# Performance work log

Measured on AMD Instinct MI355X. Metric: run time of the kernel, lower is better.

The kernel has to match this reference:

```python
"""Hybrid parallel-head-group backbone for a flow-matching generator over latent tokens.

Two trunk layers; each layer = adaLN-modulated RMSNorm -> ONE combined input projection whose
columns are split among three parallel head groups (multi-head latent attention with a
decoupled 2-D axial rotary key, FNet-style 2-D Fourier mixing, short gated depthwise conv),
per-group RMSNorm, concatenation, ONE output projection, gated residual; then an adaLN-modulated
gated ConvFFN (depthwise width-3 conv on the gate branch). Context tokens form an un-noised
prefix processed by the same weights, modulated by c_ctx, reading only context tokens.

Inputs : x (BATCH, SEQ, D_MODEL), c (BATCH, D_MODEL), ctx (BATCH, CTX_LEN, D_MODEL), c_ctx (D_MODEL,)
         plus per-layer parameters stacked on a leading DEPTH axis.
Output : latent stream (BATCH, SEQ, D_MODEL).
"""
import jax, jax.numpy as jnp
from jax import lax

D_MODEL = 1024
BATCH = 8
SEQ = 2048
DEPTH = 2

CTX_LEN = 256
GRID_W = 64
MLA_HEADS = 4
QK_NOPE = 128
QK_ROPE = 64
V_DIM = 128
Q_LORA = 384
KV_LORA = 256
MLA_W = MLA_HEADS * V_DIM
FNET_GROUPS = 4
FNET_W = 256
CONV_W = 256
D_MIX = MLA_W + FNET_W + CONV_W
MLA_IN = Q_LORA + KV_LORA + QK_ROPE
D_IN = MLA_IN + FNET_W + 3 * CONV_W
D_FF = 2816
ROPE_THETA = 10000.0
Q_BLOCK = 128
EPS = 1e-6
SM_SCALE = (QK_NOPE + QK_ROPE) ** -0.5


def rmsnorm(x, g):
    xf = x.astype(jnp.float32)
    y = xf * lax.rsqrt(jnp.mean(xf * xf, axis=-1, keepdims=True) + EPS)
    return (y * g.astype(jnp.float32)).astype(x.dtype)


def modulate(h, shift, scale):
    return h * (1 + scale) + shift


def dwconv3(x, w, b):
    xp = jnp.pad(x, ((0, 0), (1, 1), (0, 0)))
    return xp[:, :-2] * w[0] + xp[:, 1:-1] * w[1] + xp[:, 2:] * w[2] + b


def axial_rope_tables(n_tokens):
    rows = n_tokens // GRID_W
    r = jnp.repeat(jnp.arange(rows), GRID_W).astype(jnp.float32)
    cidx = jnp.tile(jnp.arange(GRID_W), rows).astype(jnp.float32)
    half = QK_ROPE // 2
    inv = ROPE_THETA ** (-jnp.arange(0, half, 2, dtype=jnp.float32) / half)
    ang = jnp.stack([r[:, None] * inv, cidx[:, None] * inv], axis=1)
    return jnp.cos(ang), jnp.sin(ang)


def apply_axial_rope(x, cos, sin):
    shp = x.shape
    xf = x.astype(jnp.float32).reshape(shp[:-1] + (2, 2, QK_ROPE // 4))
    x1, x2 = xf[..., 0, :], xf[..., 1, :]
    out = jnp.stack([x1 * cos - x2 * sin, x1 * sin + x2 * cos], axis=-2)
    return out.reshape(shp).astype(x.dtype)


def mla_project(p, w_uq, q_norm_g, w_ukv, kv_norm_g, rope):
    cq = rmsnorm(p[..., :Q_LORA], q_norm_g)
    ckv = rmsnorm(p[..., Q_LORA:Q_LORA + KV_LORA], kv_norm_g)
    k_rope = p[..., Q_LORA + KV_LORA:]
    q = jnp.einsum('blr,rhd->blhd', cq, w_uq)
    kv = jnp.einsum('blr,rhd->blhd', ckv, w_ukv)
    q_nope, q_rope = q[..., :QK_NOPE], q[..., QK_NOPE:]
    k_nope, v = kv[..., :QK_NOPE], kv[..., QK_NOPE:]
    if rope is not None:
        cos, sin = rope
        q_rope = apply_axial_rope(q_rope, cos[:, None], sin[:, None])
        k_rope = apply_axial_rope(k_rope, cos, sin)
    return q_nope, q_rope, k_nope, k_rope, v


def mla_attend(q_n, q_r, k_n, k_r, v):
    s = (jnp.einsum('bqhd,bkhd->bhqk', q_n, k_n)
         + jnp.einsum('bqhr,bkr->bhqk', q_r, k_r)).astype(jnp.float32) * SM_SCALE
    p = jax.nn.softmax(s, axis=-1).astype(v.dtype)
    return jnp.einsum('bhqk,bkhd->bqhd', p, v)


def mla_attend_blocked(q_n, q_r, k_n, k_r, v):
    B, L, H, _ = q_n.shape
    nb = L // Q_BLOCK
    qn_b = jnp.moveaxis(q_n.reshape(B, nb, Q_BLOCK, H, QK_NOPE), 1, 0)
    qr_b = jnp.moveaxis(q_r.reshape(B, nb, Q_BLOCK, H, QK_ROPE), 1, 0)
    out = lax.map(lambda qs: mla_attend(qs[0], qs[1], k_n, k_r, v), (qn_b, qr_b))
    return jnp.moveaxis(out, 0, 1).reshape(B, L, H * V_DIM)


def fourier_mix(u):
    B, L, _ = u.shape
    ug = u.astype(jnp.float32).reshape(B, L, FNET_GROUPS, FNET_W // FNET_GROUPS)
    y = jnp.fft.fft2(ug, axes=(1, 3), norm='ortho').real
    return y.reshape(B, L, FNET_W).astype(u.dtype)


def short_gated_conv(p, w, b):
    bg, cg, xv = p[..., :CONV_W], p[..., CONV_W:2 * CONV_W], p[..., 2 * CONV_W:]
    return bg * dwconv3(cg * xv, w, b)


def merge_groups(att, p_rest, sconv_w, sconv_b, out_norm_g, w_out):
    y_f = fourier_mix(p_rest[..., :FNET_W])
    y_c = short_gated_conv(p_rest[..., FNET_W:], sconv_w, sconv_b)
    y = jnp.concatenate([rmsnorm(att, out_norm_g[:MLA_W]),
                         rmsnorm(y_f, out_norm_g[MLA_W:MLA_W + FNET_W]),
                         rmsnorm(y_c, out_norm_g[MLA_W + FNET_W:])], axis=-1)
    return y @ w_out


def conv_ffn(x, shift, scale, g, w_up, cw, cb, w_down):
    h = modulate(rmsnorm(x, g), shift, scale)
    u = h @ w_up
    gate = dwconv3(u[..., :D_FF], cw, cb)
    return (jax.nn.silu(gate) * u[..., D_FF:]) @ w_down


def setup_inputs(seed: int = 0) -> dict:
    key = jax.random.key(seed)
    ks = jax.random.split(key, 24)
    f32 = jnp.float32
    nrm = lambda k, shp, s: jax.random.normal(k, shp, f32) * s
    L = DEPTH
    return {
        "x": nrm(ks[0], (BATCH, SEQ, D_MODEL), 1.0),
        "c": nrm(ks[1], (BATCH, D_MODEL), 1.0),
        "ctx": nrm(ks[2], (BATCH, CTX_LEN, D_MODEL), 1.0),
        "c_ctx": nrm(ks[3], (D_MODEL,), 1.0),
        "ada_w": nrm(ks[4], (L, D_MODEL, 6 * D_MODEL), D_MODEL ** -0.5),
        "ada_b": nrm(ks[5], (L, 6 * D_MODEL), 0.02),
        "norm1_g": 1.0 + nrm(ks[6], (L, D_MODEL), 0.02),
        "w_in": nrm(ks[7], (L, D_MODEL, D_IN), D_MODEL ** -0.5),
        "q_norm_g": 1.0 + nrm(ks[8], (L, Q_LORA), 0.02),
        "kv_norm_g": 1.0 + nrm(ks[9], (L, KV_LORA), 0.02),
        "w_uq": nrm(ks[10], (L, Q_LORA, MLA_HEADS, QK_NOPE + QK_ROPE), Q_LORA ** -0.5),
        "w_ukv": nrm(ks[11], (L, KV_LORA, MLA_HEADS, QK_NOPE + V_DIM), KV_LORA ** -0.5),
        "sconv_w": nrm(ks[12], (L, 3, CONV_W), 3 ** -0.5),
        "sconv_b": nrm(ks[13], (L, CONV_W), 0.02),
        "out_norm_g": 1.0 + nrm(ks[14], (L, D_MIX), 0.02),
        "w_out": nrm(ks[15], (L, D_MIX, D_MODEL), D_MIX ** -0.5),
        "norm2_g": 1.0 + nrm(ks[16], (L, D_MODEL), 0.02),
        "w_up": nrm(ks[17], (L, D_MODEL, 2 * D_FF), D_MODEL ** -0.5),
        "ffconv_w": nrm(ks[18], (L, 3, D_FF), 3 ** -0.5),
        "ffconv_b": nrm(ks[19], (L, D_FF), 0.02),
        "w_down": nrm(ks[20], (L, D_FF, D_MODEL), D_FF ** -0.5),
        "final_g": 1.0 + nrm(ks[21], (D_MODEL,), 0.02),
    }


def reference(x, c, ctx, c_ctx, ada_w, ada_b, norm1_g, w_in, q_norm_g, kv_norm_g, w_uq, w_ukv,
              sconv_w, sconv_b, out_norm_g, w_out, norm2_g, w_up, ffconv_w, ffconv_b, w_down,
              final_g):
    B, S, _ = x.shape
    rope = axial_rope_tables(S)
    x_lat, x_ctx = x, ctx
    for l in range(DEPTH):
        last = l == DEPTH - 1
        mod_l = (jax.nn.silu(c) @ ada_w[l] + ada_b[l])[:, None, :]
        mod_c = (jax.nn.silu(c_ctx) @ ada_w[l] + ada_b[l])[None, None, :]
        sh1, sc1, ga1, sh2, sc2, ga2 = jnp.split(mod_l, 6, axis=-1)
        csh1, csc1, cga1, csh2, csc2, cga2 = jnp.split(mod_c, 6, axis=-1)

        p_lat = modulate(rmsnorm(x_lat, norm1_g[l]), sh1, sc1) @ w_in[l]
        p_ctx = modulate(rmsnorm(x_ctx, norm1_g[l]), csh1, csc1) @ w_in[l]
        ql_n, ql_r, kl_n, kl_r, vl = mla_project(p_lat[..., :MLA_IN], w_uq[l], q_norm_g[l],
                                                 w_ukv[l], kv_norm_g[l], rope)
        qc_n, qc_r, kc_n, kc_r, vc = mla_project(p_ctx[..., :MLA_IN], w_uq[l], q_norm_g[l],
                                                 w_ukv[l], kv_norm_g[l], None)
        k_n = jnp.concatenate([kc_n, kl_n], axis=1)
        k_r = jnp.concatenate([kc_r, kl_r], axis=1)
        v = jnp.concatenate([vc, vl], axis=1)
        att_lat = mla_attend_blocked(ql_n, ql_r, k_n, k_r, v)
        y_lat = merge_groups(att_lat, p_lat[..., MLA_IN:], sconv_w[l], sconv_b[l],
                             out_norm_g[l], w_out[l])
        x_lat_new = x_lat + ga1 * y_lat
        if not last:
            att_ctx = mla_attend(qc_n, qc_r, kc_n, kc_r, vc).reshape(B, -1, MLA_W)
            y_ctx = merge_groups(att_ctx, p_ctx[..., MLA_IN:], sconv_w[l], sconv_b[l],
                                 out_norm_g[l], w_out[l])
            x_ctx = x_ctx + cga1 * y_ctx
        x_lat = x_lat_new

        x_lat = x_lat + ga2 * conv_ffn(x_lat, sh2, sc2, norm2_g[l], w_up[l], ffconv_w[l],
                                       ffconv_b[l], w_down[l])
        if not last:
            x_ctx = x_ctx + cga2 * conv_ffn(x_ctx, csh2, csc2, norm2_g[l], w_up[l], ffconv_w[l],
                                            ffconv_b[l], w_down[l])
    return rmsnorm(x_lat, final_g)
```

## Files before the change

### kernel.hip

```cpp
#include <hip/hip_runtime.h>
#include <hip/hip_bf16.h>
#include <cstdio>
#include <cstdint>
#include <cmath>
namespace pg8 {
#define PG8_LAS __attribute__((address_space(3)))
typedef unsigned short bf16_t;
typedef short bf16x8 __attribute__((ext_vector_type(8)));
typedef float f32x4 __attribute__((ext_vector_type(4)));
typedef float f32x2 __attribute__((ext_vector_type(2)));
typedef unsigned u32x4 __attribute__((ext_vector_type(4)));
typedef unsigned u32x2 __attribute__((ext_vector_type(2)));
constexpr int BM = 256, BK = 64, HALF = 128, HTB = HALF * BK * 2  , STAGE_BYTES = 8 * HTB, NXCD = 8, WGM = 8;

__host__ __device__ __forceinline__ int lds_byte(int r, int c) { const int st = (r >> 4) * 2 + (c >> 5), rr = r & 15, cc = c & 31, ob = rr * 64 + cc * 2; return st * 1024 + (ob ^ (((ob >> 9) & 1) << 5)); }
__host__ __device__ __forceinline__ void stage_rc(int b, int& R, int& C) { const int st = b / 1024, sb = b % 1024, swz = sb ^ (((sb >> 9) & 1) << 5); R = (st >> 1) * 16 + swz / 64; C = (st & 1) * 32 + (swz % 64) / 2; }
__host__ __device__ __forceinline__ int perm32(int rho) { const int n = rho >> 4, i = rho & 15; return 8 * (i >> 2) + 4 * n + (i & 3); }

struct Unit { int pm, pn, arow, kofs, nt; };
struct Gemm { const bf16_t* A; const bf16_t* Bt; int nM, nN, K, lda; };

struct StaticOrder {
    int nM, nN, nwg, G, c, ntk;
    __device__ __forceinline__ void init(int nM_, int nN_, int G_, int c_, int K_) { nM = nM_; nN = nN_; nwg = nM * nN; G = G_; c = c_; ntk = K_ / BK; }
    __device__ __forceinline__ bool next_mn(int i, int& pm, int& pn) const {
        const long L = (long)i * G + c; if (L >= nwg) return false;
        int wgid = (int)L; { const int q = nwg / NXCD, r = nwg % NXCD, xcd = wgid % NXCD, off = wgid / NXCD; wgid = (xcd < r ? xcd * (q + 1) : r * (q + 1) + (xcd - r) * q) + off; }
        const int nig = WGM * nN, gid = wgid / nig, fm = gid * WGM, gsz = (nM - fm) < WGM ? (nM - fm) : WGM;
        pm = fm + ((wgid % nig) % gsz); pn = (wgid % nig) / gsz; return true;
    }
    typedef Unit UnitT;
    __device__ __forceinline__ bool next(int i, Unit& u) const { if (!next_mn(i, u.pm, u.pn)) return false; u.arow = u.pm * BM; u.kofs = 0; u.nt = ntk; return true; }
};

__device__ __forceinline__ unsigned cvt_pk_bf16(float lo, float hi) { unsigned r; asm volatile("v_cvt_pk_bf16_f32 %0, %1, %2" : "=v"(r) : "v"(lo), "v"(hi)); return r; }

template <class Epi, class Sched>
__device__ __forceinline__ void gemm_phase(PG8_LAS unsigned char* lds, const Gemm g, const Sched& S, const Epi& E) {
    int tid = threadIdx.x; asm volatile("" : "+v"(tid));
    const int wid = __builtin_amdgcn_readfirstlane(tid >> 6), lane = tid & 63, wr = wid >> 2, wc = wid & 3, fr = lane & 15, fq = lane >> 4;
    const int K = g.K, lda = g.lda;
    unsigned voffA[2], voffB[2];
#pragma unroll
    for (int i = 0; i < 2; ++i) { int R, C; stage_rc(tid * 16 + i * 8192, R, C); const int Rb = Epi::PERM ? ((R & ~31) + perm32(R & 31)) : R;
        voffA[i] = (unsigned)(R * lda + C) * 2u; voffB[i] = (unsigned)(Rb * K + C) * 2u; }
    const size_t kstep = (size_t)(BK * 2);
    const size_t hstepA = (size_t)HALF * lda * 2, hstepB = (size_t)HALF * K * 2;
    const size_t tstepB = 2 * hstepB;
    const unsigned ldsw = (unsigned)wid * 1024u;
    const int aoff = lds_byte(wr * 64 + fr, fq * 8), boff = lds_byte(wc * 32 + fr, fq * 8);
#define PG8_SA(b, h) (((b) * 2 + (h)) * HTB)
#define PG8_SB(b, h) ((4 + (b) * 2 + (h)) * HTB)
#define PG8_STAGE(bufoff, gbase, voff) do { _Pragma("unroll") for (int _i = 0; _i < 2; ++_i) \
        __builtin_amdgcn_global_load_lds((const unsigned*)((const char*)(gbase) + (voff)[_i]), (PG8_LAS unsigned*)(lds + (bufoff) + ldsw + _i * 8192), 16, 0, 0); } while (0)
#define PG8_LDA(dst, b, h) do { _Pragma("unroll") for (int m = 0; m < 4; ++m) _Pragma("unroll") for (int k = 0; k < 2; ++k) dst[m][k] = *(const PG8_LAS bf16x8*)(lds + PG8_SA(b, h) + aoff + m * 2048 + k * 1024); } while (0)
#define PG8_LDB(dst, b, h) do { _Pragma("unroll") for (int n = 0; n < 2; ++n) _Pragma("unroll") for (int k = 0; k < 2; ++k) dst[n][k] = *(const PG8_LAS bf16x8*)(lds + PG8_SB(b, h) + boff + n * 2048 + k * 1024); } while (0)
#define PG8_MMA(ai, bj, At, Bt) do { __builtin_amdgcn_s_setprio(1); _Pragma("unroll") for (int m = 0; m < 4; ++m) _Pragma("unroll") for (int n = 0; n < 2; ++n) _Pragma("unroll") for (int k = 0; k < 2; ++k) \
        acc[ai][bj][m][n] = __builtin_amdgcn_mfma_f32_16x16x32_bf16(Bt[n][k], At[m][k], acc[ai][bj][m][n], 0, 0, 0); __builtin_amdgcn_s_setprio(0); } while (0)
#define PG8_WAIT_V(n) asm volatile("s_waitcnt vmcnt(" #n ")" ::: "memory")
#define PG8_WAIT_L(n) asm volatile("s_waitcnt lgkmcnt(" #n ")" ::: "memory")
#define PG8_BAR __builtin_amdgcn_s_barrier()
#define PG8_SCHED __builtin_amdgcn_sched_barrier(0)
    typename Sched::UnitT cur, nxt; int ui = 0;
    if (!S.next(0, cur)) return;
    f32x4 acc[2][2][4][2];
#pragma unroll
    for (int a = 0; a < 2; ++a)
#pragma unroll
        for (int b = 0; b < 2; ++b)
#pragma unroll
            for (int m = 0; m < 4; ++m)
#pragma unroll
                for (int n = 0; n < 2; ++n) acc[a][b][m][n] = (f32x4){0.f, 0.f, 0.f, 0.f};
    bf16x8 At[4][2], B0[2][2], B1[2][2];
    const char* cA = (const char*)g.A + (ptrdiff_t)cur.arow * (ptrdiff_t)(lda * 2) + cur.kofs * 2; const char* cB = (const char*)g.Bt + (size_t)cur.pn * tstepB + cur.kofs * 2;
    PG8_STAGE(PG8_SB(0, 0), cB, voffB); PG8_STAGE(PG8_SB(0, 1), cB + hstepB, voffB); PG8_STAGE(PG8_SA(0, 0), cA, voffA); PG8_STAGE(PG8_SA(0, 1), cA + hstepA, voffA);
    if (wr == 1) PG8_BAR;
    PG8_WAIT_V(2); PG8_BAR;
    PG8_STAGE(PG8_SB(1, 0), cB + kstep, voffB); PG8_STAGE(PG8_SA(1, 0), cA + kstep, voffA); PG8_STAGE(PG8_SB(1, 1), cB + hstepB + kstep, voffB);
    PG8_WAIT_V(6); PG8_BAR;
    for (;;) {
        const bool has_next = S.next(ui + 1, nxt);
        const char* nA = has_next ? (const char*)g.A + (ptrdiff_t)nxt.arow * (ptrdiff_t)(lda * 2) + nxt.kofs * 2 : cA; const char* nB = has_next ? (const char*)g.Bt + (size_t)nxt.pn * tstepB + nxt.kofs * 2 : cB;
        const int nt = cur.nt;
        for (int t = 0; t < nt; t += 2) {
            const bool last = (t == nt - 2);
            const char* a1 = cA + (size_t)(t + 1) * kstep;
            const char* a2 = last ? nA : cA + (size_t)(t + 2) * kstep; const char* b2 = last ? nB : cB + (size_t)(t + 2) * kstep;
            const char* a3 = a2 + kstep; const char* b3 = b2 + kstep;
            PG8_LDB(B0, 0, 0); PG8_LDB(B1, 0, 1); PG8_SCHED; PG8_LDA(At, 0, 0); PG8_STAGE(PG8_SA(1, 1), a1 + hstepA, voffA);
            PG8_WAIT_V(8); PG8_WAIT_L(0); PG8_BAR; PG8_MMA(0, 0, At, B0); PG8_MMA(0, 1, At, B1); PG8_BAR; PG8_SCHED;
            PG8_LDA(At, 0, 1); PG8_STAGE(PG8_SB(0, 0), b2, voffB); PG8_STAGE(PG8_SB(0, 1), b2 + hstepB, voffB); PG8_STAGE(PG8_SA(0, 0), a2, voffA);
            PG8_WAIT_V(8); PG8_WAIT_L(0); PG8_BAR; PG8_MMA(1, 0, At, B0); PG8_MMA(1, 1, At, B1); PG8_BAR; PG8_SCHED;
            PG8_LDB(B0, 1, 0); PG8_LDB(B1, 1, 1); PG8_SCHED; PG8_LDA(At, 1, 0); PG8_STAGE(PG8_SA(0, 1), a2 + hstepA, voffA);
            PG8_WAIT_V(8); PG8_WAIT_L(0); PG8_BAR; PG8_MMA(0, 0, At, B0); PG8_MMA(0, 1, At, B1); PG8_BAR; PG8_SCHED;
            PG8_LDA(At, 1, 1); PG8_STAGE(PG8_SB(1, 0), b3, voffB); PG8_STAGE(PG8_SB(1, 1), b3 + hstepB, voffB); PG8_STAGE(PG8_SA(1, 0), a3, voffA);
            PG8_WAIT_V(8); PG8_WAIT_L(0); PG8_BAR; PG8_MMA(1, 0, At, B0); PG8_MMA(1, 1, At, B1); PG8_BAR; PG8_SCHED;
        }
        if (wr == 0) PG8_BAR;
        E(acc, cur, wr, wc, fr, fq);
        if (!has_next) break;
#pragma unroll
        for (int a = 0; a < 2; ++a)
#pragma unroll
            for (int b = 0; b < 2; ++b)
#pragma unroll
                for (int m = 0; m < 4; ++m)
#pragma unroll
                    for (int n = 0; n < 2; ++n) acc[a][b][m][n] = (f32x4){0.f, 0.f, 0.f, 0.f};
        cur = nxt; cA = nA; cB = nB; ++ui;
        if (wr == 1) PG8_BAR;
    }
    PG8_WAIT_V(0);
    PG8_BAR;
#undef PG8_SA
#undef PG8_SB
#undef PG8_STAGE
#undef PG8_LDA
#undef PG8_LDB
#undef PG8_MMA
#undef PG8_WAIT_V
#undef PG8_WAIT_L
#undef PG8_BAR
#undef PG8_SCHED
}
}
namespace pg8 {
constexpr float RMS_EPS = 1e-6f;
template <class T> __device__ __forceinline__ T gld(const void* base, unsigned boff) { return *(const T*)((const char*)base + boff); }
template <class T> __device__ __forceinline__ void gst(void* base, unsigned boff, T v) { *(T*)((char*)base + boff) = v; }

struct EpiWin {
    static constexpr bool PERM = true;
    bf16_t* O; int ldc; float* ssq;
    const float* ssx; const float* pb;
    __device__ __forceinline__ void operator()(const f32x4 (&acc)[2][2][4][2], const Unit& u, int wr, int wc, int fr_in, int fq_in) const {
        int t_ = threadIdx.x; asm volatile("" : "+v"(t_)); const int fr = t_ & 15, fq = (t_ >> 4) & 3; (void)fr_in; (void)fq_in;
        const int row0 = u.pm * BM + wr * 64 + fr; const int col0 = u.pn * BM + wc * 32 + 8 * fq;
        const bool fused = ssx != nullptr;
        f32x4 bv[2][2];
#pragma unroll
        for (int bj = 0; bj < 2; ++bj)
#pragma unroll
            for (int n = 0; n < 2; ++n) bv[bj][n] = fused ? gld<f32x4>(pb, (unsigned)((u.pm < 64 ? (u.pm >> 3) : 8) * 2048 + col0 + bj * HALF + 4 * n) * 4u) : (f32x4){0.f, 0.f, 0.f, 0.f};
#pragma unroll
        for (int ai = 0; ai < 2; ++ai)
#pragma unroll
            for (int m = 0; m < 4; ++m) { const int row = row0 + ai * HALF + m * 16; const unsigned ob = ((unsigned)row * (unsigned)ldc + (unsigned)col0) * 2u;
                float rs = 1.0f;
                if (fused) { const f32x4 s4 = gld<f32x4>(ssx, ((unsigned)row * 16u + 4u * fq) * 4u); float ss = (s4[0] + s4[1]) + (s4[2] + s4[3]); ss += __shfl_xor(ss, 16); ss += __shfl_xor(ss, 32);
                    rs = __builtin_amdgcn_rsqf(ss * (1.0f / 1024.0f) + RMS_EPS); }
#pragma unroll
                for (int bj = 0; bj < 2; ++bj) { const f32x4 v0 = acc[ai][bj][m][0] * rs + bv[bj][0], v1 = acc[ai][bj][m][1] * rs + bv[bj][1];
                    u32x4 w; w.x = cvt_pk_bf16(v0[0], v0[1]); w.y = cvt_pk_bf16(v0[2], v0[3]); w.z = cvt_pk_bf16(v1[0], v1[1]); w.w = cvt_pk_bf16(v1[2], v1[3]);
                    gst<u32x4>(O, ob + bj * HALF * 2, w);
                    const int hf = 2 * u.pn + bj;
                    if (hf < 5) {
                        float s = (v0[0] * v0[0] + v0[1] * v0[1]) + (v0[2] * v0[2] + v0[3] * v0[3]) + (v1[0] * v1[0] + v1[1] * v1[1]) + (v1[2] * v1[2] + v1[3] * v1[3]);
                        s += __shfl_xor(s, 16); s += __shfl_xor(s, 32);
                        if (fq == 0) gst<float>(ssq, ((unsigned)row * 20u + hf * 4 + wc) * 4u, s);
                    } }
                if (m & 1) asm volatile("" ::: "memory"); }
    }
};

struct EpiFold {
    static constexpr bool PERM = true;
    bf16_t* WinT; unsigned lstride;
    __device__ __forceinline__ void operator()(const f32x4 (&acc)[2][2][4][2], const Unit& u, int wr, int wc, int fr_in, int fq_in) const {
        int t_ = threadIdx.x; asm volatile("" : "+v"(t_)); const int fr = t_ & 15, fq = (t_ >> 4) & 3; (void)fr_in; (void)fq_in;
        bf16_t* O = WinT + (size_t)(u.pn >> 2) * lstride;
        const int row0 = 768 + u.pm * BM + wr * 64 + fr; const int col0 = (u.pn & 3) * BM + wc * 32 + 8 * fq;
#pragma unroll
        for (int ai = 0; ai < 2; ++ai)
#pragma unroll
            for (int m = 0; m < 4; ++m) { const unsigned ob = ((unsigned)(row0 + ai * HALF + m * 16) * 1024u + (unsigned)col0) * 2u;
#pragma unroll
                for (int bj = 0; bj < 2; ++bj) { const f32x4 v0 = acc[ai][bj][m][0], v1 = acc[ai][bj][m][1];
                    u32x4 w; w.x = cvt_pk_bf16(v0[0], v0[1]); w.y = cvt_pk_bf16(v0[2], v0[3]); w.z = cvt_pk_bf16(v1[0], v1[1]); w.w = cvt_pk_bf16(v1[2], v1[3]);
                    gst<u32x4>(O, ob + bj * HALF * 2, w); } }
    }
};

struct EpiQ {
    static constexpr bool PERM = false;
    bf16_t* Q; const float* ssq; const float* ropec; const float* ropes;
    __device__ __forceinline__ void operator()(const f32x4 (&acc)[2][2][4][2], const Unit& u, int wr, int wc, int fr_in, int fq_in) const {
        int t_ = threadIdx.x; asm volatile("" : "+v"(t_)); const int fr = t_ & 15, fq = (t_ >> 4) & 3; (void)fr_in; (void)fq_in;
        const int row0 = u.pm * BM + wr * 64 + fr; const bool lat = u.pm < 64;
#pragma unroll
        for (int ai = 0; ai < 2; ++ai)
#pragma unroll
            for (int m = 0; m < 4; ++m) { const int row = row0 + ai * HALF + m * 16;
                const unsigned sb = ((unsigned)row * 20u + 3u * fq) * 4u; float ss = (gld<float>(ssq, sb) + gld<float>(ssq, sb + 4)) + gld<float>(ssq, sb + 8);
                ss += __shfl_xor(ss, 16); ss += __shfl_xor(ss, 32);
                const float rs = __builtin_amdgcn_rsqf(ss * (1.0f / 384.0f) + RMS_EPS);
                const int t = row & 2047;
#pragma unroll
                for (int bj = 0; bj < 2; ++bj) { const int gcol = u.pn * BM + bj * HALF + wc * 32;
                    const int w = gcol % 192; f32x4 x1 = acc[ai][bj][m][0] * rs, x2 = acc[ai][bj][m][1] * rs;
                    if (lat && w >= 128) { const int pos = (w >= 160) ? (t & 63) : (t >> 6);
                        const unsigned rb = (unsigned)(pos * 16 + 4 * fq) * 4u; const f32x4 c = gld<f32x4>(ropec, rb), s = gld<f32x4>(ropes, rb);
                        const f32x4 y1 = x1 * c - x2 * s, y2 = x1 * s + x2 * c; x1 = y1; x2 = y2; }
                    const unsigned qb = ((unsigned)row * 768u + (unsigned)(gcol + 4 * fq)) * 2u;
                    u32x2 a; a.x = cvt_pk_bf16(x1[0], x1[1]); a.y = cvt_pk_bf16(x1[2], x1[3]); gst<u32x2>(Q, qb, a);
                    u32x2 b; b.x = cvt_pk_bf16(x2[0], x2[1]); b.y = cvt_pk_bf16(x2[2], x2[3]); gst<u32x2>(Q, qb + 32, b); }
                if (m & 1) asm volatile("" ::: "memory"); }
    }
};

struct EpiKV {
    static constexpr bool PERM = true;
    bf16_t* Kb; bf16_t* Vb; const float* ssq;
    __device__ __forceinline__ void operator()(const f32x4 (&acc)[2][2][4][2], const Unit& u, int wr, int wc, int fr_in, int fq_in) const {
        int t_ = threadIdx.x; asm volatile("" : "+v"(t_)); const int fr = t_ & 15, fq = (t_ >> 4) & 3; (void)fr_in; (void)fq_in;
        const int row0 = u.pm * BM + wr * 64 + fr; const int cw = wc * 32 + 8 * fq;
#pragma unroll
        for (int ai = 0; ai < 2; ++ai)
#pragma unroll
            for (int m = 0; m < 4; ++m) { const int row = row0 + ai * HALF + m * 16;
                const unsigned sb = ((unsigned)row * 20u + 12u + 2u * fq) * 4u; float ss = gld<float>(ssq, sb) + gld<float>(ssq, sb + 4);
                ss += __shfl_xor(ss, 16); ss += __shfl_xor(ss, 32);
                const float rs = __builtin_amdgcn_rsqf(ss * (1.0f / 256.0f) + RMS_EPS);
#pragma unroll
                for (int bj = 0; bj < 2; ++bj) { const f32x4 v0 = acc[ai][bj][m][0] * rs, v1 = acc[ai][bj][m][1] * rs;
                    u32x4 w; w.x = cvt_pk_bf16(v0[0], v0[1]); w.y = cvt_pk_bf16(v0[2], v0[3]); w.z = cvt_pk_bf16(v1[0], v1[1]); w.w = cvt_pk_bf16(v1[2], v1[3]);
                    if (bj == 0) gst<u32x4>(Kb, ((unsigned)row * 768u + (unsigned)(192 * u.pn + cw)) * 2u, w);
                    else gst<u32x4>(Vb, ((unsigned)row * 512u + (unsigned)(128 * u.pn + cw)) * 2u, w); }
                if (m & 1) asm volatile("" ::: "memory"); }
    }
};

struct EpiFnet {
    static constexpr bool PERM = true;
    bf16_t* Y; int rowbase, seqlen; float scale; unsigned slice_stride;
    __device__ __forceinline__ void operator()(const f32x4 (&acc)[2][2][4][2], const Unit& u, int wr, int wc, int fr_in, int fq_in) const {
        int t_ = threadIdx.x; asm volatile("" : "+v"(t_)); const int fr = t_ & 15, fq = (t_ >> 4) & 3; (void)fr_in; (void)fq_in;
        const int k0 = u.pm * BM + wr * 64 + fr; const int cw = wc * 32 + 8 * fq;
        bf16_t* Yb = Y + (size_t)(u.kofs >> 10) * slice_stride;
#pragma unroll
        for (int ai = 0; ai < 2; ++ai)
#pragma unroll
            for (int m = 0; m < 4; ++m) { const int row = rowbase + u.pn * seqlen + k0 + ai * HALF + m * 16; const unsigned yb = ((unsigned)row * 256u + (unsigned)cw) * 2u;
#pragma unroll
                for (int bj = 0; bj < 2; ++bj) { const f32x4 v0 = acc[ai][bj][m][0] * scale, v1 = acc[ai][bj][m][1] * scale;
                    u32x4 w; w.x = cvt_pk_bf16(v0[0], v0[1]); w.y = cvt_pk_bf16(v0[2], v0[3]); w.z = cvt_pk_bf16(v1[0], v1[1]); w.w = cvt_pk_bf16(v1[2], v1[3]);
                    gst<u32x4>(Yb, yb + bj * HALF * 2, w); } }
    }
};

struct EpiRes {
    static constexpr bool PERM = true;
    const bf16_t* base_lat; const bf16_t* base_ctx; bf16_t* out_lat; bf16_t* out_ctx; const float* mod; int gofs;
    bf16_t* xs; float* ssx; const float* ng; const float* scmod; int scofs;
    float gmul;
    __device__ __forceinline__ void operator()(const f32x4 (&acc)[2][2][4][2], const Unit& u, int wr, int wc, int fr_in, int fq_in) const {
        int t_ = threadIdx.x; asm volatile("" : "+v"(t_)); const int fr = t_ & 15, fq = (t_ >> 4) & 3; (void)fr_in; (void)fq_in;
        const bool lat = u.pm < 64; const int r = lat ? (u.pm >> 3) : 8;
        const bf16_t* base = lat ? base_lat : base_ctx; bf16_t* out = lat ? out_lat : out_ctx;
        const float* gate = mod + r * 6144 + gofs;
        const int row0 = (lat ? u.pm : u.pm - 64) * BM + wr * 64 + fr; const int col0 = u.pn * BM + wc * 32 + 8 * fq;
        const int grow0 = u.pm * BM + wr * 64 + fr;
        const bool prod = xs != nullptr;
        f32x4 gv[2][2], gs[2][2];
#pragma unroll
        for (int bj = 0; bj < 2; ++bj)
#pragma unroll
            for (int n = 0; n < 2; ++n) { const unsigned cb = (unsigned)(col0 + bj * HALF + n * 4) * 4u; gv[bj][n] = gld<f32x4>(gate, cb) * gmul;
                gs[bj][n] = prod ? gld<f32x4>(ng, cb) * (gld<f32x4>(scmod, (unsigned)(r * 6144 + scofs) * 4u + cb) + 1.0f) : (f32x4){0.f, 0.f, 0.f, 0.f}; }
#pragma unroll
        for (int ai = 0; ai < 2; ++ai)
#pragma unroll
            for (int m = 0; m < 4; ++m) { const unsigned off = ((unsigned)(row0 + ai * HALF + m * 16) * 1024u + (unsigned)col0) * 2u;
                const unsigned xoff = ((unsigned)(grow0 + ai * HALF + m * 16) * 1024u + (unsigned)col0) * 2u; float ss = 0.f;
#pragma unroll
                for (int bj = 0; bj < 2; ++bj) { const unsigned o2 = off + (unsigned)(bj * HALF) * 2u; const u32x4 bw = gld<u32x4>(base, o2);
                    f32x4 x0, x1;
                    x0[0] = __builtin_bit_cast(float, bw.x << 16); x0[1] = __builtin_bit_cast(float, bw.x & 0xffff0000u); x0[2] = __builtin_bit_cast(float, bw.y << 16); x0[3] = __builtin_bit_cast(float, bw.y & 0xffff0000u);
                    x1[0] = __builtin_bit_cast(float, bw.z << 16); x1[1] = __builtin_bit_cast(float, bw.z & 0xffff0000u); x1[2] = __builtin_bit_cast(float, bw.w << 16); x1[3] = __builtin_bit_cast(float, bw.w & 0xffff0000u);
                    x0 = x0 + gv[bj][0] * acc[ai][bj][m][0]; x1 = x1 + gv[bj][1] * acc[ai][bj][m][1];
                    u32x4 w; w.x = cvt_pk_bf16(x0[0], x0[1]); w.y = cvt_pk_bf16(x0[2], x0[3]); w.z = cvt_pk_bf16(x1[0], x1[1]); w.w = cvt_pk_bf16(x1[2], x1[3]);
                    gst<u32x4>(out, o2, w);
                    if (prod) { ss += ((x0[0] * x0[0] + x0[1] * x0[1]) + (x0[2] * x0[2] + x0[3] * x0[3])) + ((x1[0] * x1[0] + x1[1] * x1[1]) + (x1[2] * x1[2] + x1[3] * x1[3]));
                        const f32x4 h0 = x0 * gs[bj][0], h1 = x1 * gs[bj][1];
                        u32x4 hw; hw.x = cvt_pk_bf16(h0[0], h0[1]); hw.y = cvt_pk_bf16(h0[2], h0[3]); hw.z = cvt_pk_bf16(h1[0], h1[1]); hw.w = cvt_pk_bf16(h1[2], h1[3]);
                        gst<u32x4>(xs, xoff + (unsigned)(bj * HALF) * 2u, hw); } }
                if (prod) { ss += __shfl_xor(ss, 16); ss += __shfl_xor(ss, 32); if (fq == 0) gst<float>(ssx, ((unsigned)(grow0 + ai * HALF + m * 16) * 16u + (unsigned)(4 * u.pn + wc)) * 4u, ss); }
                if (m == 3) asm volatile("" ::: "memory"); }
    }
};

struct UnitUp : Unit { int seq0, seq1, olo, ohi; };
struct EpiUp {
    static constexpr bool PERM = true;
    bf16_t* act; const float* cw; const float* cb; PG8_LAS float* xb;
    const float* ssx; const float* ub;
    __device__ __forceinline__ void operator()(f32x4 (&acc)[2][2][4][2], const UnitUp& u, int wr, int wc, int fr_in, int fq_in) const {
        int t_ = threadIdx.x; asm volatile("" : "+v"(t_)); const int fr = t_ & 15, fq = (t_ >> 4) & 3; (void)fr_in; (void)fq_in;
        const int lane = fq * 16 + fr;
        const int ccol = wc * 32 + 8 * fq;
        const int gc = u.pn * HALF + ccol;
        PG8_LAS float* CW = xb + 1024;
        const float cwld = (t_ < 384) ? gld<float>(cw, (unsigned)((t_ >> 7) * 2816 + u.pn * HALF + (t_ & 127)) * 4u) : gld<float>(cb, (unsigned)(u.pn * HALF + (t_ & 127)) * 4u);
        { const int bidx = (u.pm < 72) ? (u.pm / 9) : 8; const unsigned ubb = (unsigned)(bidx * 5632 + u.pn * BM + ccol) * 4u;
          const f32x4 ug0 = gld<f32x4>(ub, ubb), ug1 = gld<f32x4>(ub, ubb + 16), uv0 = gld<f32x4>(ub, ubb + HALF * 4), uv1 = gld<f32x4>(ub, ubb + HALF * 4 + 16);
#pragma unroll
          for (int ai = 0; ai < 2; ++ai)
#pragma unroll
            for (int m = 0; m < 4; ++m) { const int g = u.arow + ai * HALF + wr * 64 + m * 16 + fr; const bool ok = (g >= u.seq0) && (g < u.seq1);
                const int gcl = g < 0 ? 0 : g;
                const f32x4 s4 = gld<f32x4>(ssx, ((unsigned)gcl * 16u + 4u * fq) * 4u); float ss = (s4[0] + s4[1]) + (s4[2] + s4[3]); ss += __shfl_xor(ss, 16); ss += __shfl_xor(ss, 32);
                const float rs = __builtin_amdgcn_rsqf(ss * (1.0f / 1024.0f) + RMS_EPS);
                f32x4 a0 = acc[ai][0][m][0] * rs + ug0, a1 = acc[ai][0][m][1] * rs + ug1;
#pragma unroll
                for (int e2 = 0; e2 < 4; ++e2) { a0[e2] = ok ? a0[e2] : 0.f; a1[e2] = ok ? a1[e2] : 0.f; }
                acc[ai][0][m][0] = a0; acc[ai][0][m][1] = a1;
                acc[ai][1][m][0] = acc[ai][1][m][0] * rs + uv0; acc[ai][1][m][1] = acc[ai][1][m][1] * rs + uv1;
                if (m & 1) asm volatile("" ::: "memory"); } }
        PG8_LAS float* XF = xb; PG8_LAS float* XL = xb + 512;
        const bool isF = (fr == 0), isL = (fr == 15);
#pragma unroll
        for (int ai = 0; ai < 2; ++ai) { const int blk = 2 * ai + wr;
            f32x4 s0, s1;
#pragma unroll
            for (int e = 0; e < 4; ++e) { s0[e] = isF ? acc[ai][0][0][0][e] : acc[ai][0][3][0][e]; s1[e] = isF ? acc[ai][0][0][1][e] : acc[ai][0][3][1][e]; }
            PG8_LAS float* dst = xb + (isF ? 0 : 512) + blk * 128 + ccol;
            if (isF || isL) { *(PG8_LAS f32x4*)dst = s0; *(PG8_LAS f32x4*)(dst + 4) = s1; } }
        CW[t_] = cwld;
        asm volatile("s_waitcnt lgkmcnt(0)" ::: "memory"); __builtin_amdgcn_s_barrier(); asm volatile("" ::: "memory");
        const int lup = (lane & 48) | ((lane - 1) & 15), ldn = (lane & 48) | ((lane + 1) & 15);
#pragma unroll
        for (int ai = 0; ai < 2; ++ai) { const int blk = 2 * ai + wr;
#pragma unroll
            for (int n = 0; n < 2; ++n) {
                const f32x4 w0 = *(const PG8_LAS f32x4*)(CW + ccol + 4 * n), w1 = *(const PG8_LAS f32x4*)(CW + 128 + ccol + 4 * n), w2 = *(const PG8_LAS f32x4*)(CW + 256 + ccol + 4 * n), bb = *(const PG8_LAS f32x4*)(CW + 384 + ccol + 4 * n);
                f32x4 xprev = (f32x4){0.f, 0.f, 0.f, 0.f}, xnext = (f32x4){0.f, 0.f, 0.f, 0.f};
                if (blk > 0) xprev = *(const PG8_LAS f32x4*)(XL + (blk - 1) * 128 + ccol + 4 * n);
                if (blk < 3) xnext = *(const PG8_LAS f32x4*)(XF + (blk + 1) * 128 + ccol + 4 * n);
#pragma unroll
                for (int e = 0; e < 4; ++e) {
                    float cur[4], up[4], dn[4];
#pragma unroll
                    for (int m = 0; m < 4; ++m) cur[m] = acc[ai][0][m][n][e];
#pragma unroll
                    for (int m = 0; m < 4; ++m) {
                        const float tu = isL ? (m > 0 ? cur[m > 0 ? m - 1 : 0] : xprev[e]) : cur[m];
                        const float td = isF ? (m < 3 ? cur[m < 3 ? m + 1 : 3] : xnext[e]) : cur[m];
                        up[m] = __shfl(tu, lup); dn[m] = __shfl(td, ldn); }
                    float rr[4];
#pragma unroll
                    for (int m = 0; m < 4; ++m) { const float cv = w0[e] * up[m] + w1[e] * cur[m] + w2[e] * dn[m] + bb[e];
                        const float sg = cv * __builtin_amdgcn_rcpf(1.0f + __expf(-cv));
                        rr[m] = sg * acc[ai][1][m][n][e]; }
                    asm volatile("" : "+v"(rr[0]), "+v"(rr[1]), "+v"(rr[2]), "+v"(rr[3]));
#pragma unroll
                    for (int m = 0; m < 4; ++m) acc[ai][0][m][n][e] = rr[m];
                }
            }
#pragma unroll
            for (int m = 0; m < 4; ++m) { const int tr = ai * HALF + wr * 64 + m * 16 + fr; const int g = u.arow + tr;
                if (tr >= u.olo && tr <= u.ohi && g < u.seq1) { const f32x4 v0 = acc[ai][0][m][0], v1 = acc[ai][0][m][1];
                    u32x4 w; w.x = cvt_pk_bf16(v0[0], v0[1]); w.y = cvt_pk_bf16(v0[2], v0[3]); w.z = cvt_pk_bf16(v1[0], v1[1]); w.w = cvt_pk_bf16(v1[2], v1[3]);
                    gst<u32x4>(act, ((unsigned)g * 2816u + (unsigned)gc) * 2u, w); } }
            asm volatile("" ::: "memory");
        }
        asm volatile("s_waitcnt lgkmcnt(0)" ::: "memory"); __builtin_amdgcn_s_barrier(); asm volatile("" ::: "memory");
    }
};
}
namespace att {
using bf16x8 = __attribute__((ext_vector_type(8))) short;
using s16x4  = __attribute__((ext_vector_type(4))) short;
using f32x16 = __attribute__((ext_vector_type(16))) float;
using u32x4  = __attribute__((ext_vector_type(4))) unsigned;
typedef unsigned short bf16_t;
constexpr int NW = 8, QBLK = 32, KVBLK = 64;
constexpr int LDQ = 768, LDK = 768, LDV = 512, LDO = 1024;
constexpr float SCALE = 0.07216878364870322f;
constexpr float THR = 8.f;
constexpr int SHM_V = KVBLK * 128 * 2, SHM_K = KVBLK * 192 * 2;
constexpr int OFF_V = 0, OFF_K = 2 * SHM_V, OFF_WS = 2 * SHM_V + 2 * SHM_K, OFF_QR = OFF_WS + NW * 64 * 4, SHM_ATTN = OFF_QR + NW * 4096;
#define KSWZ(row, colB) ((row) * 384 + ((colB) ^ (((row) & 7) << 4)))
#define SBAR() __builtin_amdgcn_sched_barrier(0)
__device__ __forceinline__ int crow(int r, int hi) { return (r & 3) + 8 * (r >> 2) + 4 * hi; }
__device__ __forceinline__ unsigned cvtpk(float lo, float hi) { unsigned r; asm volatile("v_cvt_pk_bf16_f32 %0, %1, %2" : "=v"(r) : "v"(lo), "v"(hi)); return r; }

__device__ __forceinline__ void partialSM(f32x16& p0, f32x16& p1, float& m_reg, float& mn, float& alpha) {
  constexpr float C = SCALE * 1.4426950408889634f;
  float pmax = p0[0];
#pragma unroll
  for (int r = 1; r < 16; ++r) pmax = fmaxf(pmax, p0[r]);
#pragma unroll
  for (int r = 0; r < 16; ++r) pmax = fmaxf(pmax, p1[r]);
  { auto rr = __builtin_amdgcn_permlane32_swap(__float_as_uint(pmax), __float_as_uint(pmax), false, false);
    pmax = fmaxf(__uint_as_float(rr[0]), __uint_as_float(rr[1])); }
  if (__builtin_expect(__all(pmax - m_reg <= THR / SCALE), 1)) { mn = m_reg; alpha = 1.f; }
  else { mn = fmaxf(m_reg, pmax); alpha = __builtin_amdgcn_exp2f((m_reg - mn) * C); m_reg = mn; }
  float mnC = -mn * C;
#pragma unroll
  for (int r = 0; r < 16; ++r) p0[r] = fmaf(p0[r], C, mnC);
#pragma unroll
  for (int r = 0; r < 16; ++r) p1[r] = fmaf(p1[r], C, mnC);
#pragma unroll
  for (int r = 0; r < 16; ++r) p0[r] = __builtin_amdgcn_exp2f(p0[r]);
}
__device__ __forceinline__ void finishSM(f32x16& p0, f32x16& p1, float alpha, float& l_reg, bf16x8& pa0, bf16x8& pa1, bf16x8& pa2, bf16x8& pa3) {
#pragma unroll
  for (int r = 0; r < 16; ++r) p1[r] = __builtin_amdgcn_exp2f(p1[r]);
  float ps = 0;
#pragma unroll
  for (int r = 0; r < 16; ++r) ps += p0[r];
#pragma unroll
  for (int r = 0; r < 16; ++r) ps += p1[r];
  { auto rr = __builtin_amdgcn_permlane32_swap(__float_as_uint(ps), __float_as_uint(ps), false, false);
    ps = __uint_as_float(rr[0]) + __uint_as_float(rr[1]); }
  l_reg = l_reg * alpha + ps;
#define PK4(P, BASE, OUT) do { unsigned a0 = cvtpk(P[BASE + 0], P[BASE + 1]), a1 = cvtpk(P[BASE + 2], P[BASE + 3]);   \
    unsigned b0 = cvtpk(P[BASE + 4], P[BASE + 5]), b1 = cvtpk(P[BASE + 6], P[BASE + 7]);                              \
    auto r0 = __builtin_amdgcn_permlane32_swap(a0, b0, false, false); auto r1 = __builtin_amdgcn_permlane32_swap(a1, b1, false, false); \
    u32x4 w = {r0[0], r1[0], r0[1], r1[1]}; OUT = *reinterpret_cast<bf16x8*>(&w); } while (0)
  PK4(p0, 0, pa0); PK4(p0, 8, pa1); PK4(p1, 0, pa2); PK4(p1, 8, pa3);
#undef PK4
}
__device__ __forceinline__ void qkt(f32x16& p0, f32x16& p1, const char* Ks, const bf16x8* qr, const char* Qr, int r32, int hi) {
  p0 = f32x16{}; p1 = f32x16{};
#pragma unroll
  for (int d0 = 0; d0 < 12; ++d0) { int cb = (d0 * 16 + hi * 8) * 2;
    bf16x8 b0 = *reinterpret_cast<const bf16x8*>(Ks + KSWZ(r32, cb));
    bf16x8 b1 = *reinterpret_cast<const bf16x8*>(Ks + KSWZ(32 + r32, cb));
    bf16x8 q;
    if (d0 < 8) q = qr[d0];
    else q = *reinterpret_cast<const bf16x8*>(Qr + r32 * 128 + ((((d0 - 8) * 16 + hi * 8) * 2) ^ ((r32 & 7) << 4)));
    p0 = __builtin_amdgcn_mfma_f32_32x32x16_bf16(b0, q, p0, 0, 0, 0);
    p1 = __builtin_amdgcn_mfma_f32_32x32x16_bf16(b1, q, p1, 0, 0, 0); }
}
__device__ __forceinline__ int v_st(int k, int c) { const int kk = (k & ~0xC) | ((k & 4) << 1) | ((k & 8) >> 1); return ((kk >> 3) * 4 + (c >> 5)) * 512 + ((kk & 7) * 32 + (c & 31)) * 2; }
__device__ __forceinline__ int v_rd_base(int lane) { return ((lane & 3) << 3) | (((lane >> 2) & 3) << 6) | (((lane >> 4) & 1) << 5) | (((lane >> 5) & 1) << 8); }
constexpr int v_rd_off(int d0, int ks, int half) { return d0 * 512 + ks * 4096 + half * 2048; }
template <int OFF> __device__ __forceinline__ s16x4 tr_read(int vb) {
  s16x4 r; asm volatile("ds_read_b64_tr_b16 %0, %1 offset:%2" : "=&v"(r) : "v"(vb), "i"(OFF) : "memory"); return r;
}
template <int D0> __device__ __forceinline__ void pv_one(f32x16& od, int vb, bf16x8 pa0, bf16x8 pa1, bf16x8 pa2, bf16x8 pa3) {
  const s16x4 l0 = tr_read<v_rd_off(D0, 0, 0)>(vb), h0 = tr_read<v_rd_off(D0, 0, 1)>(vb), l1 = tr_read<v_rd_off(D0, 1, 0)>(vb), h1 = tr_read<v_rd_off(D0, 1, 1)>(vb);
  const s16x4 l2 = tr_read<v_rd_off(D0, 2, 0)>(vb), h2 = tr_read<v_rd_off(D0, 2, 1)>(vb), l3 = tr_read<v_rd_off(D0, 3, 0)>(vb), h3 = tr_read<v_rd_off(D0, 3, 1)>(vb);
  asm volatile("s_waitcnt lgkmcnt(0)" ::: "memory"); SBAR();
#define PK(L, H) (bf16x8){L[0], L[1], L[2], L[3], H[0], H[1], H[2], H[3]}
  od = __builtin_amdgcn_mfma_f32_32x32x16_bf16(pa0, PK(l0, h0), od, 0, 0, 0);
  od = __builtin_amdgcn_mfma_f32_32x32x16_bf16(pa1, PK(l1, h1), od, 0, 0, 0);
  od = __builtin_amdgcn_mfma_f32_32x32x16_bf16(pa2, PK(l2, h2), od, 0, 0, 0);
  od = __builtin_amdgcn_mfma_f32_32x32x16_bf16(pa3, PK(l3, h3), od, 0, 0, 0);
#undef PK
}
__device__ __forceinline__ void pv_d0(f32x16* o, int vb, bf16x8 pa0, bf16x8 pa1, bf16x8 pa2, bf16x8 pa3) {
  pv_one<0>(o[0], vb, pa0, pa1, pa2, pa3); pv_one<1>(o[1], vb, pa0, pa1, pa2, pa3); pv_one<2>(o[2], vb, pa0, pa1, pa2, pa3); pv_one<3>(o[3], vb, pa0, pa1, pa2, pa3);
}

__device__ __forceinline__ void attn_unit(const bf16_t* __restrict__ Qb, const bf16_t* __restrict__ Kg, const bf16_t* __restrict__ Vg, bf16_t* __restrict__ Ob,
                                          int r0, int n0, int r1, int NT, char* lds) {
  int tid = threadIdx.x; asm volatile("" : "+v"(tid));
  const int wid = tid >> 6, lane = tid & 63, r32 = lane & 31, hi = lane >> 5;
  char* V_lds = lds + OFF_V; char* K_lds = lds + OFF_K;
  float* ws = (float*)(lds + OFF_WS) + wid * 64; float* li_l = ws; float* al_l = ws + 32;
  float m_reg = -1e30f, l_reg = 0; f32x16 o[4] = {}; bf16x8 qr[8];
  const bf16_t* Qw = Qb + (long)(wid * QBLK + r32) * LDQ + hi * 8;
  char* Qr = lds + OFF_QR + wid * 4096;
#pragma unroll
  for (int d0 = 0; d0 < 8; ++d0) qr[d0] = *reinterpret_cast<const bf16x8*>(Qw + d0 * 16);
#pragma unroll
  for (int d0 = 8; d0 < 12; ++d0) { const bf16x8 q = *reinterpret_cast<const bf16x8*>(Qw + d0 * 16);
    *reinterpret_cast<bf16x8*>(Qr + r32 * 128 + ((((d0 - 8) * 16 + hi * 8) * 2) ^ ((r32 & 7) << 4))) = q; }
  const int sr = tid >> 4, sc = (tid & 15) * 8, vst0 = v_st(sr, sc), vst1 = v_st(32 + sr, sc);
  unsigned kgo[3], kst[3];
#pragma unroll
  for (int i = 0; i < 3; ++i) { const int id = tid + 512 * i, kr_ = id / 24, kc_ = id % 24; kgo[i] = (unsigned)(kr_ * LDK + kc_ * 8) * 2u; kst[i] = (unsigned)KSWZ(kr_, kc_ * 16); }
  const unsigned vgo0 = (unsigned)(sr * LDV + sc) * 2u, vgo1 = vgo0 + 32u * LDV * 2u;
  const int vb0 = (int)(uintptr_t)V_lds + v_rd_base(lane);
  bf16x8 vs0, vs1, ks0, ks1, ks2;
#define TROW(j) ((j) < n0 ? r0 + 64 * (j) : r1 + 64 * ((j) - n0))
#define SLOAD(j) do { const long tr_ = TROW(j); const char* Vt = (const char*)(Vg + tr_ * LDV); const char* Kt = (const char*)(Kg + tr_ * LDK);     \
    vs0 = *reinterpret_cast<const bf16x8*>(Vt + vgo0); vs1 = *reinterpret_cast<const bf16x8*>(Vt + vgo1); \
    ks0 = *reinterpret_cast<const bf16x8*>(Kt + kgo[0]); ks1 = *reinterpret_cast<const bf16x8*>(Kt + kgo[1]); ks2 = *reinterpret_cast<const bf16x8*>(Kt + kgo[2]); } while (0)
#define SWRITE(b) do { *(bf16x8*)(V_lds + (b) * SHM_V + vst0) = vs0; *(bf16x8*)(V_lds + (b) * SHM_V + vst1) = vs1; \
    *(bf16x8*)(K_lds + (b) * SHM_K + kst[0]) = ks0; *(bf16x8*)(K_lds + (b) * SHM_K + kst[1]) = ks1; *(bf16x8*)(K_lds + (b) * SHM_K + kst[2]) = ks2; } while (0)
#define RESC(a) do { if (__any((a) < 1.f)) { if (hi == 0) al_l[r32] = (a); asm volatile("s_waitcnt lgkmcnt(0)" ::: "memory"); \
    _Pragma("unroll") for (int d = 0; d < 4; ++d) _Pragma("unroll") for (int r = 0; r < 16; ++r) o[d][r] *= al_l[crow(r, hi)]; } } while (0)
  f32x16 pA0, pA1, pB0, pB1; float mnA, mnB, alA, alB; bf16x8 pa0, pa1, pa2, pa3;
  SLOAD(0); asm volatile("s_waitcnt vmcnt(0)" ::: "memory"); SWRITE(0); __syncthreads();
  qkt(pA0, pA1, K_lds, qr, Qr, r32, hi); partialSM(pA0, pA1, m_reg, mnA, alA);
  SLOAD(1);
  asm volatile("s_waitcnt vmcnt(0)" ::: "memory"); SWRITE(1); __syncthreads();
  for (int j = 1; j + 1 < NT; j += 2) {
    SBAR(); qkt(pB0, pB1, K_lds + SHM_K, qr, Qr, r32, hi);
    finishSM(pA0, pA1, alA, l_reg, pa0, pa1, pa2, pa3); SBAR();
    SLOAD(j + 1); SBAR();
    pv_d0(o, vb0, pa0, pa1, pa2, pa3); partialSM(pB0, pB1, m_reg, mnB, alB);
    __syncthreads(); asm volatile("s_waitcnt vmcnt(0)" ::: "memory"); SWRITE(0);
    RESC(alB); __syncthreads();
    SBAR(); qkt(pA0, pA1, K_lds, qr, Qr, r32, hi);
    finishSM(pB0, pB1, alB, l_reg, pa0, pa1, pa2, pa3); SBAR();
    SLOAD(j + 2); SBAR();
    pv_d0(o, vb0 + SHM_V, pa0, pa1, pa2, pa3); partialSM(pA0, pA1, m_reg, mnA, alA);
    __syncthreads(); asm volatile("s_waitcnt vmcnt(0)" ::: "memory"); SWRITE(1);
    RESC(alA); __syncthreads();
  }
  SBAR(); qkt(pB0, pB1, K_lds + SHM_K, qr, Qr, r32, hi);
  finishSM(pA0, pA1, alA, l_reg, pa0, pa1, pa2, pa3); SBAR();
  pv_d0(o, vb0, pa0, pa1, pa2, pa3); partialSM(pB0, pB1, m_reg, mnB, alB);
  __syncthreads(); RESC(alB);
  finishSM(pB0, pB1, alB, l_reg, pa0, pa1, pa2, pa3); SBAR();
  pv_d0(o, vb0 + SHM_V, pa0, pa1, pa2, pa3);
  if (hi == 0) li_l[r32] = l_reg; asm volatile("s_waitcnt lgkmcnt(0)" ::: "memory");
  float rli[16];
#pragma unroll
  for (int r = 0; r < 16; ++r) rli[r] = __builtin_amdgcn_rcpf(li_l[crow(r, hi)]);
  __syncthreads();
  { bf16_t* stg = (bf16_t*)(lds + wid * 8192);
#pragma unroll
    for (int r = 0; r < 16; ++r) { const int orow = crow(r, hi);
#pragma unroll
      for (int d0 = 0; d0 < 4; ++d0) { const unsigned pk = cvtpk(o[d0][r] * rli[r], 0.f); stg[orow * 128 + d0 * 32 + r32] = (bf16_t)(pk & 0xffffu); } }
    asm volatile("s_waitcnt lgkmcnt(0)" ::: "memory");
    bf16_t* Ow = Ob + (long)(wid * QBLK) * LDO;
#pragma unroll
    for (int i = 0; i < 8; ++i) { const int row = i * 4 + (lane >> 4), ch = lane & 15; const u32x4 v = *(const u32x4*)(stg + row * 128 + ch * 8); *(u32x4*)(Ow + (long)row * LDO + ch * 8) = v; } }
  __syncthreads();
#undef TROW
#undef SLOAD
#undef SWRITE
#undef RESC
}
#undef KSWZ
#undef SBAR
}
constexpr int NWAVES = 8;
#ifndef MK_SPLIT
#define MK_SPLIT 0
#endif

constexpr int DM = 1024, NB = 8, SL = 2048, CL = 256, MLAT = NB * SL, MCTX = NB * CL, MT = MLAT + MCTX;
constexpr int NIN = 2048;
constexpr int FF = 2816, NUP = 2 * FF;
constexpr int NPH = 20;
constexpr float EPS = 1e-6f;

constexpr size_t MiB = 1u << 20;
constexpr size_t WS_CTL = 0, CTL_ZERO_BYTES = 64 * 1024;
constexpr size_t WS_MOD = 1 * MiB;
constexpr size_t WS_ROPE = 1 * MiB + 512 * 1024;
constexpr size_t WS_SSQ = 2 * MiB;
constexpr size_t WS_WIN = 4 * MiB, WIN_STRIDE = (size_t)NIN * DM * 2;
constexpr size_t WS_WUQ = 12 * MiB, WUQ_STRIDE = (size_t)768 * 384 * 2;
constexpr size_t WS_WUKV = 13 * MiB + 256 * 1024, WUKV_STRIDE = (size_t)1024 * 256 * 2;
constexpr size_t WS_WOUT = 14 * MiB + 512 * 1024, WOUT_STRIDE = (size_t)DM * DM * 2;
constexpr size_t WS_WUP = 19 * MiB, WUP_STRIDE = (size_t)NUP * DM * 2;
constexpr size_t WS_WDOWN = 41 * MiB, WDOWN_STRIDE = (size_t)DM * FF * 2;
constexpr size_t WS_DFT = 52 * MiB;
constexpr size_t WS_DFTC = 68 * MiB;
constexpr size_t WS_CST = 68 * MiB + 256 * 1024;
constexpr size_t WS_WF = 248 * MiB;
constexpr size_t WS_XCTX = 69 * MiB;
constexpr size_t WS_XN = 77 * MiB;
constexpr size_t WS_Q = WS_XN, WS_YC = WS_XN + 27 * MiB;
constexpr size_t WS_P = 113 * MiB;
constexpr size_t WS_YCAT = WS_P, WS_ACT = WS_P;
constexpr size_t WS_YFP = WS_P + 36 * MiB;
constexpr size_t WS_K = 185 * MiB;
constexpr size_t WS_V = 212 * MiB;
constexpr size_t WS_ZT = 230 * MiB;
constexpr size_t WS_ZTC = WS_ZT + 16 * MiB;
constexpr size_t WS_SSX = 250 * MiB;
constexpr size_t WS_PB = 252 * MiB;
constexpr size_t WS_UB = 253 * MiB;
constexpr size_t WS_END = 254 * MiB;
static_assert(WS_WUQ + 2 * WUQ_STRIDE <= WS_WUKV && WS_WUKV + 2 * WUKV_STRIDE <= WS_WOUT && WS_WOUT + 2 * WOUT_STRIDE <= WS_WUP && WS_WUP + 2 * WUP_STRIDE <= WS_WDOWN && WS_WDOWN + 2 * WDOWN_STRIDE <= WS_DFT, "weights map");
static_assert(WS_SSQ + (size_t)MT * 80 <= WS_WIN && WS_XN + (size_t)MT * DM * 2 <= WS_P && WS_P + (size_t)MT * NIN * 2 <= WS_K && WS_K + (size_t)MT * 768 * 2 <= WS_V && WS_V + (size_t)MT * 512 * 2 <= WS_ZT, "activation map");
static_assert(WS_ACT + (size_t)MT * FF * 2 <= WS_V && WS_YC + (size_t)MT * 256 * 2 <= WS_P, "overlay map");
constexpr int CW_BAR = 4096;

constexpr int RING_OFF = 0, RING_BYTES = 131072;
constexpr int LDSCTL_OFF = RING_BYTES, MISC_OFF = LDSCTL_OFF + 320, PTR_OFF = LDSCTL_OFF + 512, EPIX_OFF = LDSCTL_OFF + 1024;
constexpr int LDS_BYTES = 147456;
static_assert(EPIX_OFF + 4096 <= LDS_BYTES, "LDS map");

#define GAS __attribute__((address_space(1)))
#define LAS __attribute__((address_space(3)))
typedef unsigned short bf16;
typedef unsigned v4u __attribute__((ext_vector_type(4)));
typedef unsigned v2u __attribute__((ext_vector_type(2)));
typedef float f32x4 __attribute__((ext_vector_type(4)));
typedef GAS unsigned gu32;
#define RLX_AGENT __ATOMIC_RELAXED, __HIP_MEMORY_SCOPE_AGENT
#define LDS_WAIT() asm volatile("s_waitcnt lgkmcnt(0)" ::: "memory")
#define VM_WAIT() asm volatile("s_waitcnt vmcnt(0)" ::: "memory")
__device__ __forceinline__ unsigned f2bf(float f) { unsigned u = __builtin_bit_cast(unsigned, f); return (u + 0x7fffu + ((u >> 16) & 1u)) >> 16; }
__device__ __forceinline__ unsigned pk2(float lo, float hi) { return f2bf(lo) | (f2bf(hi) << 16); }
__device__ __forceinline__ float bf2f(unsigned h) { return __builtin_bit_cast(float, h << 16); }

#define XB_TMO      128
#define XB_XCNT(j)  (256  + 64 * (j))
#define XB_XSUB(j)  (1280 + 64 * (j))
#define XB_XGEN(j)  (2304 + 64 * (j))
#define XB_TOP      3328
#define XB_TOPGEN   3392
#define XCD_BAR_WORDS 3456
#define XB_SPIN_CAP (1u << 20)
__device__ __forceinline__ unsigned xb_ld(unsigned* p)              { return __hip_atomic_load(p, __ATOMIC_RELAXED, __HIP_MEMORY_SCOPE_AGENT); }
__device__ __forceinline__ unsigned xb_add(unsigned* p, unsigned v) { return __hip_atomic_fetch_add(p, v, __ATOMIC_RELAXED, __HIP_MEMORY_SCOPE_AGENT); }
__device__ __forceinline__ unsigned xb_xcc_id() { return (unsigned)__builtin_amdgcn_s_getreg((3 << 11) | 20) & 0xFu; }
#define XB_SPIN(cond, bar) do { unsigned _sp = 0; while (cond) { __builtin_amdgcn_s_sleep(1); \
    if ((++_sp & 255u) == 0u) { if (xb_ld(&(bar)[XB_TMO])) break; if (_sp > XB_SPIN_CAP) { atomicAdd(&(bar)[XB_TMO], 1u); break; } } } } while (0)
struct XcdBarrier { unsigned* bar; unsigned x; volatile LAS unsigned* st; };
__device__ __forceinline__ XcdBarrier xcd_barrier_post(unsigned* bar, volatile LAS unsigned* st) {
    XcdBarrier b; b.bar = bar; b.x = xb_xcc_id(); b.st = st;
    if (threadIdx.x == 0) (void)xb_add(&bar[XB_XCNT(b.x)], 1u);
    return b;
}
__device__ __forceinline__ void xcd_barrier_complete(unsigned* bar, unsigned x, unsigned& nloc, unsigned& nx) {
    const unsigned G = gridDim.x * gridDim.y * gridDim.z;
    unsigned sum, cnt, mine, sp = 0u;
    for (;;) {
        sum = 0u; cnt = 0u; mine = 0u;
#pragma unroll
        for (unsigned j = 0; j < 16; ++j) { const unsigned c = xb_ld(&bar[XB_XCNT(j)]); sum += c; cnt += (c > 0u) ? 1u : 0u; mine = (j == x) ? c : mine; }
        if (sum == G) break;
        __builtin_amdgcn_s_sleep(1);
        if ((++sp & 255u) == 0u) { if (xb_ld(&bar[XB_TMO])) break; if (sp > XB_SPIN_CAP) { atomicAdd(&bar[XB_TMO], 1u); break; } }
    }
    nloc = mine > 0u ? mine : 1u; nx = cnt > 0u ? cnt : 1u;
}
__device__ __forceinline__ void xcd_barrier(const XcdBarrier& b) {
    asm volatile("s_waitcnt vmcnt(0)" ::: "memory");
    __syncthreads();
    if (threadIdx.x == 0) {
        unsigned* bar = b.bar;
        __builtin_amdgcn_s_waitcnt(0);
        unsigned nloc = b.st[0], nx = b.st[1];
        if (nloc == 0u) { xcd_barrier_complete(bar, b.x, nloc, nx); b.st[0] = nloc; b.st[1] = nx; }
        const unsigned old = xb_add(&bar[XB_XSUB(b.x)], 1u);
        const unsigned gen = old / nloc;
        if (old + 1u == (gen + 1u) * nloc) {
            __builtin_amdgcn_fence(__ATOMIC_RELEASE, "agent");
            asm volatile("s_waitcnt vmcnt(0)" ::: "memory");
            const unsigned og = xb_add(&bar[XB_TOP], 1u);
            const unsigned tg = og / nx;
            if (og + 1u == (tg + 1u) * nx) xb_add(&bar[XB_TOPGEN], 1u);
            else XB_SPIN(xb_ld(&bar[XB_TOPGEN]) == tg, bar);
            __builtin_amdgcn_fence(__ATOMIC_ACQUIRE, "agent");
            xb_add(&bar[XB_XGEN(b.x)], 1u);
            asm volatile("s_waitcnt vmcnt(0)" ::: "memory");
        } else {
            XB_SPIN(xb_ld(&bar[XB_XGEN(b.x)]) == gen, bar);
            __builtin_amdgcn_fence(__ATOMIC_ACQUIRE, "agent");
            asm volatile("s_waitcnt vmcnt(0)" ::: "memory");
        }
    }
    __syncthreads();
}

struct Args { const float* in[22]; float* out; unsigned char* ws; int ph_lo, ph_hi; };
enum { I_X = 0, I_C, I_CTX, I_CCTX, I_ADAW, I_ADAB, I_N1G, I_WIN, I_QNG, I_KVNG, I_WUQ, I_WUKV, I_SCW, I_SCB, I_ONG, I_WOUT, I_N2G, I_WUP, I_FCW, I_FCB, I_WDOWN, I_FING };

struct Frame {
    LAS unsigned char* lds; char* ldsg;
    volatile LAS unsigned* MISC;
    int tid, lane, wave, vcu, G, bx;
    unsigned char* ws; float* out;
};

__device__ __forceinline__ const float* inptr(const Frame& F, int i) {
    const LAS unsigned* T = (const LAS unsigned*)(F.lds + PTR_OFF) + 2 * i;
    const unsigned lo = __builtin_amdgcn_readfirstlane(T[0]), hi = __builtin_amdgcn_readfirstlane(T[1]);
    return (const float*)(const GAS float*)(((unsigned long long)hi << 32) | (unsigned long long)lo);
}
__device__ __forceinline__ float wave_sum(float v) {
#pragma unroll
    for (int o = 1; o < 64; o <<= 1) v += __shfl_xor(v, o);
    return v;
}

__device__ __forceinline__ void tr_item(const float* W, int ldw, int k0, int c0, bf16* WT, int ldt, int r0, const float* ks, LAS float* scr, int lane) {
    f32x4 v[8];
#pragma unroll
    for (int i = 0; i < 8; ++i) { const int kk = 8 * i + (lane >> 3); v[i] = *(const GAS f32x4*)(W + (size_t)(k0 + kk) * ldw + c0 + 4 * (lane & 7)); }
#pragma unroll
    for (int i = 0; i < 8; ++i) { const int kk = 8 * i + (lane >> 3); const float sc = ks ? ks[k0 + kk] : 1.0f; LAS float* d = scr + kk * 33 + 4 * (lane & 7);
        d[0] = v[i][0] * sc; d[1] = v[i][1] * sc; d[2] = v[i][2] * sc; d[3] = v[i][3] * sc; }
    LDS_WAIT(); asm volatile("" ::: "memory");
    const int c = lane & 7;
#pragma unroll
    for (int j = 0; j < 4; ++j) { const int n = (lane >> 3) + 8 * j; const LAS float* s = scr + (8 * c) * 33 + n;
        v4u o; o.x = pk2(s[0 * 33], s[1 * 33]); o.y = pk2(s[2 * 33], s[3 * 33]); o.z = pk2(s[4 * 33], s[5 * 33]); o.w = pk2(s[6 * 33], s[7 * 33]);
        *(GAS v4u*)(WT + (size_t)(r0 + n) * ldt + k0 + 8 * c) = o; }
    LDS_WAIT(); asm volatile("" ::: "memory");
}
__device__ __forceinline__ void p0_prologue(Frame& F, int sub) {
    unsigned char* ws = F.ws;
    float* MOD = (float*)(ws + WS_MOD);
    if (F.bx < 192 && (sub & 1)) {
        const int l = F.bx / 96, cb = F.bx % 96;
        LAS float* S = (LAS float*)(F.lds + F.wave * 4608);
        const float* cin = inptr(F, I_C); const float* cctx = inptr(F, I_CCTX);
        for (int i = F.lane; i < 9 * 128; i += 64) { const int r = i >> 7, kk = i & 127, k = 128 * F.wave + kk; const float cv = (r < 8) ? cin[r * 1024 + k] : cctx[k]; S[i] = cv / (1.0f + __expf(-cv)); }
        LDS_WAIT(); asm volatile("" ::: "memory");
        f32x4 acc[9];
#pragma unroll
        for (int r = 0; r < 9; ++r) acc[r] = (f32x4){0.f, 0.f, 0.f, 0.f};
        const int kr = F.lane >> 4, cl = F.lane & 15;
        const float* W = inptr(F, I_ADAW) + (size_t)l * 1024 * 6144 + (size_t)(128 * F.wave) * 6144 + 64 * cb + 4 * cl;
#pragma unroll 4
        for (int i = 0; i < 32; ++i) { const int kk = 4 * i + kr; const f32x4 w = *(const f32x4*)(W + (size_t)kk * 6144);
#pragma unroll
            for (int r = 0; r < 9; ++r) acc[r] += w * S[r * 128 + kk]; }
        LAS float* RED = (LAS float*)(F.lds + 40960);
#pragma unroll
        for (int r = 0; r < 9; ++r)
#pragma unroll
            for (int e = 0; e < 4; ++e) { float v = acc[r][e]; v += __shfl_xor(v, 16); v += __shfl_xor(v, 32); if (kr == 0) RED[(F.wave * 9 + r) * 64 + 4 * cl + e] = v; }
        __syncthreads();
        for (int i = F.tid; i < 576; i += 512) { const int r = i >> 6, col = i & 63; float s = 0.f;
#pragma unroll
            for (int w = 0; w < 8; ++w) s += RED[(w * 9 + r) * 64 + col];
            MOD[(size_t)(l * 9 + r) * 6144 + 64 * cb + col] = s + inptr(F, I_ADAB)[l * 6144 + 64 * cb + col]; }
        __syncthreads();
    }
    if (F.bx == 255 % F.G) {
        float* RC = (float*)(ws + WS_ROPE); float* RS = RC + 1024;
        for (int idx = F.tid; idx < 1024; idx += 512) { const int pos = idx >> 4, i = idx & 15; const float inv = powf(10000.0f, -(float)(2 * i) / 32.0f); const float ang = (float)pos * inv; RC[idx] = cosf(ang); RS[idx] = sinf(ang); }
    }
    LAS float* scr = (LAS float*)(F.lds + F.wave * 16384);
    const int gw = F.vcu * NWAVES + F.wave, NGW = F.G * NWAVES;
    constexpr int I_WINA = 22 * 16, I_WINB = 24 * 16, I_PAD = 8, I_FOLD = 64, I_UQ = 6 * 24, I_UKV = 4 * 32, I_OUT = 16 * 32, I_UP = 16 * 176, I_DOWN = 44 * 32;
    constexpr int PER_LAYER = I_WINA + I_WINB + I_PAD + I_FOLD + I_UQ + I_UKV + I_OUT + I_UP + I_DOWN;
    constexpr int I_DFT = 2048, I_DFTC = 256, I_CST = 512;
    constexpr int NITEMS = 2 * PER_LAYER + I_DFT + I_DFTC + I_CST;
    for (int it = gw; it < NITEMS; it += NGW) {
        int r = it;
        { int cat = 2; if (r < 2 * PER_LAYER) { const int q = r % PER_LAYER;
              cat = q < I_WINA + I_WINB + I_PAD ? 1 : q < I_WINA + I_WINB + I_PAD + I_FOLD ? 3 : q < I_WINA + I_WINB + I_PAD + I_FOLD + I_UQ + I_UKV + I_OUT ? 4 : q < PER_LAYER - I_DOWN ? 5 : 6; }
          if (!((sub >> cat) & 1)) continue; }
        if (r < 2 * PER_LAYER) {
            const int l = r / PER_LAYER; r -= l * PER_LAYER;
            bf16* WinT = (bf16*)(ws + WS_WIN + l * WIN_STRIDE);
            const float* win = inptr(F, I_WIN) + (size_t)l * 1024 * 1728;
            if (r < I_WINA) { const int kb = r / 22, nb = r % 22; tr_item(win, 1728, 64 * kb, 32 * nb, WinT, 1024, 32 * nb, nullptr, scr, F.lane); continue; } r -= I_WINA;
            if (r < I_WINB) { const int kb = r / 24, nb = r % 24; tr_item(win, 1728, 64 * kb, 960 + 32 * nb, WinT, 1024, 1280 + 32 * nb, nullptr, scr, F.lane); continue; } r -= I_WINB;
            if (r < I_PAD) { const v4u z = {0u, 0u, 0u, 0u};
#pragma unroll
                for (int j = 0; j < 16; ++j) { const int q = j * 64 + F.lane; *(GAS v4u*)(WinT + (size_t)(704 + 8 * r + (q >> 7)) * 1024 + (q & 127) * 8) = z; } continue; } r -= I_PAD;
            if (r < I_FOLD) { bf16* WF = (bf16*)(ws + WS_WF) + (size_t)l * 1024 * 256;
#pragma unroll 4
                for (int i = 0; i < 16; ++i) { const int k = 16 * r + i; const f32x4 v = *(const GAS f32x4*)(win + (size_t)k * 1728 + 704 + 4 * F.lane);
                    v2u o; o.x = pk2(v[0], v[1]); o.y = pk2(v[2], v[3]); *(GAS v2u*)(WF + (size_t)k * 256 + 4 * F.lane) = o; } continue; } r -= I_FOLD;
            if (r < I_UQ) { const int kb = r / 24, nb = r % 24; tr_item(inptr(F, I_WUQ) + (size_t)l * 384 * 768, 768, 64 * kb, 32 * nb, (bf16*)(ws + WS_WUQ + l * WUQ_STRIDE), 384, 32 * nb, inptr(F, I_QNG) + l * 384, scr, F.lane); continue; } r -= I_UQ;
            if (r < I_UKV) { const int kb = r / 32, nb = r % 32; tr_item(inptr(F, I_WUKV) + (size_t)l * 256 * 1024, 1024, 64 * kb, 32 * nb, (bf16*)(ws + WS_WUKV + l * WUKV_STRIDE), 256, 32 * nb, inptr(F, I_KVNG) + l * 256, scr, F.lane); continue; } r -= I_UKV;
            if (r < I_OUT) { const int kb = r / 32, nb = r % 32; tr_item(inptr(F, I_WOUT) + (size_t)l * 1024 * 1024, 1024, 64 * kb, 32 * nb, (bf16*)(ws + WS_WOUT + l * WOUT_STRIDE), 1024, 32 * nb, inptr(F, I_ONG) + l * 1024, scr, F.lane); continue; } r -= I_OUT;
            if (r < I_UP) { const int kb = r / 176, nb = r % 176;
                const int j = nb >> 3, h = (nb >> 2) & 1, q = nb & 3;
                tr_item(inptr(F, I_WUP) + (size_t)l * 1024 * NUP, NUP, 64 * kb, h * FF + 128 * j + 32 * q, (bf16*)(ws + WS_WUP + l * WUP_STRIDE), 1024, 32 * nb, nullptr, scr, F.lane); continue; } r -= I_UP;
            { const int kb = r / 32, nb = r % 32; tr_item(inptr(F, I_WDOWN) + (size_t)l * FF * 1024, 1024, 64 * kb, 32 * nb, (bf16*)(ws + WS_WDOWN + l * WDOWN_STRIDE), FF, 32 * nb, nullptr, scr, F.lane); continue; }
        }
        r -= 2 * PER_LAYER;
        if (r < I_DFT) { const int k1 = r; bf16* D = (bf16*)(ws + WS_DFT) + (size_t)k1 * 4096;
#pragma unroll
            for (int j = 0; j < 8; ++j) { const int n0 = 512 * j + 8 * F.lane; float v[8];
#pragma unroll
                for (int e = 0; e < 8; ++e) { const int n = n0 + e, n1 = n & 2047; const float x = (float)((k1 * n1) & 2047) * (1.0f / 1024.0f); v[e] = (n < 2048) ? cospif(x) : -sinpif(x); }
                v4u o; o.x = pk2(v[0], v[1]); o.y = pk2(v[2], v[3]); o.z = pk2(v[4], v[5]); o.w = pk2(v[6], v[7]); *(GAS v4u*)(D + n0) = o; }
            continue; }
        r -= I_DFT;
        if (r >= I_DFTC) { r -= I_DFTC;
            const int sn = r >> 8, g = (r >> 6) & 3, k2 = r & 63; float v[4];
#pragma unroll
            for (int e = 0; e < 4; ++e) { const int j = 4 * F.lane + e; const float x = (float)((k2 * (j & 63)) & 63) * (1.0f / 32.0f); v[e] = ((j >> 6) == g) ? (sn ? sinpif(x) : cospif(x)) : 0.0f; }
            v2u o; o.x = pk2(v[0], v[1]); o.y = pk2(v[2], v[3]); *(GAS v2u*)((bf16*)(ws + WS_CST) + (size_t)r * 256 + 4 * F.lane) = o; continue; }
        { const int k1 = r; bf16* D = (bf16*)(ws + WS_DFTC) + (size_t)k1 * 512; const int n0 = 8 * F.lane; float v[8];
#pragma unroll
            for (int e = 0; e < 8; ++e) { const int n = n0 + e, n1 = n & 255; const float x = (float)((k1 * n1) & 255) * (1.0f / 128.0f); v[e] = (n < 256) ? cospif(x) : -sinpif(x); }
            v4u o; o.x = pk2(v[0], v[1]); o.y = pk2(v[2], v[3]); o.z = pk2(v[4], v[5]); o.w = pk2(v[6], v[7]); *(GAS v4u*)(D + n0) = o; }
    }
}

__device__ __forceinline__ void bias_item(const bf16* WT, int n, const float* mod  , int shofs, float* out, int N, int lane) {
    const v4u w0 = *(const GAS v4u*)(WT + (size_t)n * 1024 + 16 * lane), w1 = *(const GAS v4u*)(WT + (size_t)n * 1024 + 16 * lane + 8);
    float wv[16];
    wv[0] = bf2f(w0.x & 0xffffu); wv[1] = bf2f(w0.x >> 16); wv[2] = bf2f(w0.y & 0xffffu); wv[3] = bf2f(w0.y >> 16); wv[4] = bf2f(w0.z & 0xffffu); wv[5] = bf2f(w0.z >> 16); wv[6] = bf2f(w0.w & 0xffffu); wv[7] = bf2f(w0.w >> 16);
    wv[8] = bf2f(w1.x & 0xffffu); wv[9] = bf2f(w1.x >> 16); wv[10] = bf2f(w1.y & 0xffffu); wv[11] = bf2f(w1.y >> 16); wv[12] = bf2f(w1.z & 0xffffu); wv[13] = bf2f(w1.z >> 16); wv[14] = bf2f(w1.w & 0xffffu); wv[15] = bf2f(w1.w >> 16);
    for (int b = 0; b < 9; ++b) { const float* sh = mod + b * 6144 + shofs + 16 * lane; float a = 0.f;
#pragma unroll
        for (int q = 0; q < 4; ++q) { const f32x4 s = *(const f32x4*)(sh + 4 * q); a += (s[0] * wv[4 * q] + s[1] * wv[4 * q + 1]) + (s[2] * wv[4 * q + 2] + s[3] * wv[4 * q + 3]); }
        a = wave_sum(a); if (lane == 0) out[(size_t)b * N + n] = a; }
}
__device__ __forceinline__ void bias_phase(Frame& F) {
    const int gw = F.vcu * NWAVES + F.wave, NGW = F.G * NWAVES; const float* MODp = (const float*)(F.ws + WS_MOD);
    for (int it = gw; it < 2048 + 2 * 5632; it += NGW) {
        if (it < 2048) bias_item((const bf16*)(F.ws + WS_WIN + WIN_STRIDE), it, MODp + 9 * 6144, 0, (float*)(F.ws + WS_PB) + 9 * 2048, 2048, F.lane);
        else { const int q = it - 2048, l = q / 5632, n = q % 5632; bias_item((const bf16*)(F.ws + WS_WUP + l * WUP_STRIDE), n, MODp + l * 9 * 6144, 3072, (float*)(F.ws + WS_UB) + (size_t)l * 9 * 5632, 5632, F.lane); }
    }
}

__device__ __forceinline__ void norm_mod_phase(Frame& F, const float* src_lat, const float* src_ctx, int nrows, const float* g, const float* mod  , int shofs, int scofs, bf16* xb_lat, bf16* xb_ctx) {
    bf16* XN = (bf16*)(F.ws + WS_XN);
    const int gw = F.vcu * NWAVES + F.wave, NGW = F.G * NWAVES;
    for (int row = gw; row < nrows; row += NGW) {
        const float* xr = row < MLAT ? src_lat + (size_t)row * DM : src_ctx + (size_t)(row - MLAT) * DM;
        const int r = row < MLAT ? (row >> 11) : 8;
        const float* sh = mod + r * 6144 + shofs; const float* sc = mod + r * 6144 + scofs;
        f32x4 v[4]; float ss = 0.f;
#pragma unroll
        for (int j = 0; j < 4; ++j) { v[j] = *(const f32x4*)(xr + 256 * j + 4 * F.lane); ss += (v[j][0] * v[j][0] + v[j][1] * v[j][1]) + (v[j][2] * v[j][2] + v[j][3] * v[j][3]); }
        const float rstd = 1.0f / sqrtf(wave_sum(ss) * (1.0f / DM) + EPS);
        bf16* xb = row < MLAT ? xb_lat + (size_t)row * DM : xb_ctx + (size_t)(row - MLAT) * DM;
#pragma unroll
        for (int j = 0; j < 4; ++j) { const int c = 256 * j + 4 * F.lane; const f32x4 gg = *(const f32x4*)(g + c), s1 = *(const f32x4*)(sc + c), s0 = *(const f32x4*)(sh + c);
            const f32x4 h = (v[j] * rstd) * gg * (s1 + 1.0f) + s0;
            v2u o; o.x = pk2(h[0], h[1]); o.y = pk2(h[2], h[3]); *(GAS v2u*)(XN + (size_t)row * DM + c) = o;
            v2u xo; xo.x = pk2(v[j][0], v[j][1]); xo.y = pk2(v[j][2], v[j][3]); *(GAS v2u*)(xb + c) = xo; }
    }
}
__device__ __forceinline__ void qkv_rows_phase(Frame& F, int l) {
    const bf16* P = (const bf16*)(F.ws + WS_P); bf16* Kb = (bf16*)(F.ws + WS_K); bf16* YC = (bf16*)(F.ws + WS_YC);
    const float* RC = (const float*)(F.ws + WS_ROPE); const float* RS = RC + 1024;
    const float* scw = inptr(F, I_SCW) + l * 3 * 256; const float* scb = inptr(F, I_SCB) + l * 256;
    const int gw = F.vcu * NWAVES + F.wave, NGW = F.G * NWAVES;
    const int nrows_conv = (l == 0) ? MT : MLAT;
    for (int row = gw; row < MT; row += NGW) {
        const bool lat = row < MLAT; const int t = lat ? (row & 2047) : ((row - MLAT) & 255); const int L = lat ? SL : CL;
        const bf16* pr = P + (size_t)row * NIN;
        { const float v = bf2f(pr[640 + F.lane]); const float pv = __shfl_xor(v, 16); float o = v;
          if (lat) { const int j = F.lane, ax = j >> 5, i = j & 15, x2 = (j >> 4) & 1; const int pos = ax ? (t & 63) : (t >> 6); const float c = RC[pos * 16 + i], s = RS[pos * 16 + i];
              o = x2 ? (pv * s + v * c) : (v * c - pv * s); }
          const bf16 ob = (bf16)f2bf(o);
#pragma unroll
          for (int h = 0; h < 4; ++h) Kb[(size_t)row * 768 + 192 * h + 128 + F.lane] = ob; }
        if (row < nrows_conv) { const int c = 4 * F.lane;
            const v2u bgv = *(const GAS v2u*)(pr + 1280 + c);
            const v2u cg1 = *(const GAS v2u*)(pr + 1536 + c), xv1 = *(const GAS v2u*)(pr + 1792 + c);
            v2u cg0 = {0u, 0u}, xv0 = {0u, 0u}, cg2 = {0u, 0u}, xv2 = {0u, 0u};
            if (t > 0) { cg0 = *(const GAS v2u*)(pr - NIN + 1536 + c); xv0 = *(const GAS v2u*)(pr - NIN + 1792 + c); }
            if (t < L - 1) { cg2 = *(const GAS v2u*)(pr + NIN + 1536 + c); xv2 = *(const GAS v2u*)(pr + NIN + 1792 + c); }
            const f32x4 w0 = *(const f32x4*)(scw + c), w1 = *(const f32x4*)(scw + 256 + c), w2 = *(const f32x4*)(scw + 512 + c), bb = *(const f32x4*)(scb + c);
            float y[4];
#pragma unroll
            for (int e = 0; e < 4; ++e) { const unsigned sh = (e & 1) * 16; const unsigned m = 0xffffu;
                const unsigned b_ = ((e < 2 ? bgv.x : bgv.y) >> sh) & m;
                const unsigned c0_ = ((e < 2 ? cg0.x : cg0.y) >> sh) & m, x0_ = ((e < 2 ? xv0.x : xv0.y) >> sh) & m;
                const unsigned c1_ = ((e < 2 ? cg1.x : cg1.y) >> sh) & m, x1_ = ((e < 2 ? xv1.x : xv1.y) >> sh) & m;
                const unsigned c2_ = ((e < 2 ? cg2.x : cg2.y) >> sh) & m, x2_ = ((e < 2 ? xv2.x : xv2.y) >> sh) & m;
                const float u0 = bf2f(c0_) * bf2f(x0_), u1 = bf2f(c1_) * bf2f(x1_), u2 = bf2f(c2_) * bf2f(x2_);
                y[e] = bf2f(b_) * (w0[e] * u0 + w1[e] * u1 + w2[e] * u2 + bb[e]); }
            v2u o; o.x = pk2(y[0], y[1]); o.y = pk2(y[2], y[3]); *(GAS v2u*)(YC + (size_t)row * 256 + c) = o; }
    }
}
__device__ __forceinline__ void zt_phase(Frame& F, int l) {
    const bf16* P = (const bf16*)(F.ws + WS_P);
    LAS bf16* T = (LAS bf16*)(F.lds + F.wave * 16384);
    const int gw = F.vcu * NWAVES + F.wave, NGW = F.G * NWAVES;
    const int nitems = 2048 + (l == 0 ? 256 : 0);
    for (int it = gw; it < nitems; it += NGW) {
        const bool lat = it < 2048; const int r = lat ? it : it - 2048;
        const int pb = r >> 3, cb = r & 7;
        const int row0 = (lat ? 0 : MLAT) + 64 * pb; const int L = lat ? SL : CL;
        const int b = lat ? (pb >> 5) : (pb >> 2); const int n0 = (64 * pb) & (L - 1);
        bf16* ZT = lat ? (bf16*)(F.ws + WS_ZT) : (bf16*)(F.ws + WS_ZTC);
#pragma unroll
        for (int i = 0; i < 8; ++i) { const int pos = 8 * i + (F.lane >> 3), ch = F.lane & 7;
            const v4u v = *(const GAS v4u*)(P + (size_t)(row0 + pos) * NIN + 768 + 64 * cb + 8 * ch);
            LAS unsigned* d = (LAS unsigned*)(T + pos * 66 + 8 * ch); d[0] = v.x; d[1] = v.y; d[2] = v.z; d[3] = v.w; }
        LDS_WAIT(); asm volatile("" ::: "memory");
        const int sn = cb >> 2;
#pragma unroll
        for (int j = 0; j < 8; ++j) { const int chl = 8 * j + (F.lane >> 3), pc = F.lane & 7;
            unsigned e[8];
#pragma unroll
            for (int q = 0; q < 8; ++q) e[q] = T[(8 * pc + q) * 66 + chl];
            v4u o; o.x = e[0] | (e[1] << 16); o.y = e[2] | (e[3] << 16); o.z = e[4] | (e[5] << 16); o.w = e[6] | (e[7] << 16);
            const int chg = 64 * (cb & 3) + chl;
            *(GAS v4u*)(ZT + ((size_t)(b * 256 + chg) * 2 + sn) * L + n0 + 8 * pc) = o; }
        LDS_WAIT(); asm volatile("" ::: "memory");
    }
}
__device__ __forceinline__ void ycat_norm_phase(Frame& F, int nrows) {
    bf16* Y = (bf16*)(F.ws + WS_YCAT); const bf16* YC = (const bf16*)(F.ws + WS_YC); const bf16* YFP = (const bf16*)(F.ws + WS_YFP);
    const int gw = F.vcu * NWAVES + F.wave, NGW = F.G * NWAVES;
    for (int row = gw; row < nrows; row += NGW) {
        bf16* yr = Y + (size_t)row * 1024;
        const v4u a = *(const GAS v4u*)(yr + 8 * F.lane); const v2u c = *(const GAS v2u*)(YC + (size_t)row * 256 + 4 * F.lane);
        const int nsl = row < MLAT ? 4 : 1;
        float av[8], fv[4] = {0.f, 0.f, 0.f, 0.f}, cv[4];
        for (int s = 0; s < nsl; ++s) { const v2u f = *(const GAS v2u*)(YFP + ((size_t)s * MT + row) * 256 + 4 * F.lane);
            fv[0] += bf2f(f.x & 0xffffu); fv[1] += bf2f(f.x >> 16); fv[2] += bf2f(f.y & 0xffffu); fv[3] += bf2f(f.y >> 16); }
        av[0] = bf2f(a.x & 0xffffu); av[1] = bf2f(a.x >> 16); av[2] = bf2f(a.y & 0xffffu); av[3] = bf2f(a.y >> 16); av[4] = bf2f(a.z & 0xffffu); av[5] = bf2f(a.z >> 16); av[6] = bf2f(a.w & 0xffffu); av[7] = bf2f(a.w >> 16);
        cv[0] = bf2f(c.x & 0xffffu); cv[1] = bf2f(c.x >> 16); cv[2] = bf2f(c.y & 0xffffu); cv[3] = bf2f(c.y >> 16);
        float sa = 0.f, sf = 0.f, sc = 0.f;
#pragma unroll
        for (int e = 0; e < 8; ++e) sa += av[e] * av[e];
#pragma unroll
        for (int e = 0; e < 4; ++e) { sf += fv[e] * fv[e]; sc += cv[e] * cv[e]; }
        const float ra = 1.0f / sqrtf(wave_sum(sa) * (1.0f / 512.0f) + EPS), rf = 1.0f / sqrtf(wave_sum(sf) * (1.0f / 256.0f) + EPS), rc = 1.0f / sqrtf(wave_sum(sc) * (1.0f / 256.0f) + EPS);
        v4u oa; oa.x = pk2(av[0] * ra, av[1] * ra); oa.y = pk2(av[2] * ra, av[3] * ra); oa.z = pk2(av[4] * ra, av[5] * ra); oa.w = pk2(av[6] * ra, av[7] * ra);
        v2u of; of.x = pk2(fv[0] * rf, fv[1] * rf); of.y = pk2(fv[2] * rf, fv[3] * rf);
        v2u oc; oc.x = pk2(cv[0] * rc, cv[1] * rc); oc.y = pk2(cv[2] * rc, cv[3] * rc);
        *(GAS v4u*)(yr + 8 * F.lane) = oa; *(GAS v2u*)(yr + 512 + 4 * F.lane) = of; *(GAS v2u*)(yr + 768 + 4 * F.lane) = oc;
    }
}
__device__ __forceinline__ void final_norm_phase(Frame& F, const bf16* xf, const float* g) {
    const int gw = F.vcu * NWAVES + F.wave, NGW = F.G * NWAVES;
    for (int row = gw; row < MLAT; row += NGW) {
        const bf16* xr = xf + (size_t)row * DM; float* orow = F.out + (size_t)row * DM;
        f32x4 v[4]; float ss = 0.f;
#pragma unroll
        for (int j = 0; j < 4; ++j) { const v2u w = *(const GAS v2u*)(xr + 256 * j + 4 * F.lane); v[j][0] = bf2f(w.x & 0xffffu); v[j][1] = bf2f(w.x >> 16); v[j][2] = bf2f(w.y & 0xffffu); v[j][3] = bf2f(w.y >> 16);
            ss += (v[j][0] * v[j][0] + v[j][1] * v[j][1]) + (v[j][2] * v[j][2] + v[j][3] * v[j][3]); }
        const float rstd = 1.0f / sqrtf(wave_sum(ss) * (1.0f / DM) + EPS);
#pragma unroll
        for (int j = 0; j < 4; ++j) { const int c = 256 * j + 4 * F.lane; const f32x4 gg = *(const f32x4*)(g + c); *(f32x4*)(orow + c) = (v[j] * rstd) * gg; }
    }
}
#ifndef PHMASK
#define PHMASK 0xFFFF
#endif
#define PHON(x) (((PHMASK) >> (x)) & 1)
#ifndef SUBMASK
#define SUBMASK 0xFF
#endif
#define SUBON(x) (((SUBMASK) >> (x)) & 1)
struct UpOrder : pg8::StaticOrder {
    typedef pg8::UnitUp UnitT;
    __device__ __forceinline__ bool next(int i, pg8::UnitUp& u) const {
        if (!next_mn(i, u.pm, u.pn)) return false;
        u.kofs = 0; u.nt = ntk;
        if (u.pm < 72) { const int b = u.pm / 9, j = u.pm % 9; u.arow = SL * b + 254 * j - 1; u.seq0 = SL * b; u.seq1 = SL * b + SL; u.olo = 1; u.ohi = 254; }
        else { const int b = u.pm - 72; u.arow = MLAT + CL * b; u.seq0 = u.arow; u.seq1 = u.arow + CL; u.olo = 0; u.ohi = 255; }
        return true;
    }
};

struct FnetOrder {
    typedef pg8::Unit UnitT; int G, c;
    __device__ __forceinline__ bool next(int i, pg8::Unit& u) const { const int L = i * G + c; if (L >= 256) return false;
        u.pm = (L >> 3) & 7; u.pn = L & 7; u.arow = u.pm * 256; u.kofs = (L >> 6) * 1024; u.nt = 16; return true; }
};

__global__ void __launch_bounds__(NWAVES * 64, 2) mk_fwd(Args args) {
    extern __shared__ __attribute__((aligned(16))) unsigned char lds[];
    Frame F;
    F.lds = (LAS unsigned char*)lds; F.ldsg = (char*)lds;
    F.MISC = (volatile LAS unsigned*)(F.lds + MISC_OFF);
    F.tid = threadIdx.x; F.lane = F.tid & 63; F.wave = __builtin_amdgcn_readfirstlane(F.tid >> 6);
    F.G = gridDim.x; F.bx = blockIdx.x; F.vcu = (F.G % 8 == 0) ? (F.bx % 8) * (F.G / 8) + F.bx / 8 : F.bx;
    F.ws = args.ws; F.out = args.out;
    for (int u = F.tid; u < (LDS_BYTES - LDSCTL_OFF) / 4; u += NWAVES * 64) ((LAS unsigned*)(F.lds + LDSCTL_OFF))[u] = 0u;
    __syncthreads();
    if (F.tid == 0) { LAS unsigned long long* T = (LAS unsigned long long*)(F.lds + PTR_OFF);
#pragma unroll
        for (int i = 0; i < 22; ++i) T[i] = (unsigned long long)args.in[i]; }
    __syncthreads();
    XcdBarrier bar; bar.bar = (unsigned*)(F.ws + WS_CTL) + CW_BAR; bar.x = 0; bar.st = nullptr;
    if (!MK_SPLIT) bar = xcd_barrier_post((unsigned*)(F.ws + WS_CTL) + CW_BAR, F.MISC + 8);

#define MOD ((float*)(ws + WS_MOD))
#define SSQ ((float*)(ws + WS_SSQ))
#define XN ((bf16*)(ws + WS_XN))
#define P ((bf16*)(ws + WS_P))
#define Qb ((bf16*)(ws + WS_Q))
#define Kb ((bf16*)(ws + WS_K))
#define Vb ((bf16*)(ws + WS_V))
#define YCAT ((bf16*)(ws + WS_YCAT))
#define ACT ((bf16*)(ws + WS_ACT))
#define XCTX ((bf16*)(ws + WS_XCTX))
#define XBL ((bf16*)F.out + (size_t)MLAT * DM)
#define XFIN ((bf16*)(ws + WS_XN))
    LAS unsigned char* ring = F.lds + RING_OFF;

    const int ph_lo = args.ph_lo, ph_hi = args.ph_hi;
#define PHASE(k) (ph_lo <= (k) && (k) < ph_hi)
#define SEAM(k) do { if (PHASE(k) && PHASE((k) + 1)) xcd_barrier(bar); } while (0)
#ifndef P0SUB
#define P0SUB 0xFF
#endif
#ifndef RPT_PH
#define RPT_PH -1
#endif
#define RELANE() do { int t_ = threadIdx.x; asm volatile("" : "+v"(t_)); F.tid = t_; F.lane = t_ & 63; F.wave = __builtin_amdgcn_readfirstlane(t_ >> 6); } while (0)
    unsigned char* ws = F.ws;
    if (PHASE(0)) for (int rep_ = 0; rep_ < (((0) == RPT_PH) ? 2 : 1); ++rep_) { if (rep_) xcd_barrier(bar); RELANE(); if (PHON(0)) p0_prologue(F, rep_ ? P0SUB : 0xFF); }
    SEAM(0);
    for (int l = 0; l < 2; ++l) {
        const int pb = 1 + 9 * l;
        const int nMall = (l == 0) ? 72 : 64;
        if (PHASE(pb + 0)) for (int rep_ = 0; rep_ < (((pb + 0) == RPT_PH) ? 2 : 1); ++rep_) { if (rep_) xcd_barrier(bar); RELANE();
            if (l == 0) { pg8::Gemm g{(const bf16*)(ws + WS_CST), (const bf16*)(ws + WS_WF), 2, 8, 256, 256}; pg8::StaticOrder S; S.init(2, 8, F.G, F.bx, 256);
                pg8::EpiFold E{(bf16*)(ws + WS_WIN), (unsigned)(WIN_STRIDE / 2)};
                pg8::gemm_phase(ring, g, S, E); RELANE(); }
            if (PHON(1) && l == 0) norm_mod_phase(F, inptr(F, I_X), inptr(F, I_CTX), MT, inptr(F, I_N1G), MOD, 0, 1024, XBL, XCTX); }
        if (l == 0) SEAM(pb + 0);
        if (PHASE(pb + 1)) for (int rep_ = 0; rep_ < (((pb + 1) == RPT_PH) ? 2 : 1); ++rep_) { if (rep_) xcd_barrier(bar); RELANE();
            if (PHON(2)) { pg8::Gemm g{XN, (const bf16*)(ws + WS_WIN + l * WIN_STRIDE), 72, 8, 1024, 1024}; pg8::StaticOrder S; S.init(72, 8, F.G, F.bx, 1024);
                pg8::EpiWin E{P, NIN, SSQ, l == 1 ? (const float*)(ws + WS_SSX) : nullptr, (const float*)(ws + WS_PB) + 9 * 2048};
                pg8::gemm_phase(ring, g, S, E); } }
        SEAM(pb + 1);
        if (PHASE(pb + 2)) for (int rep_ = 0; rep_ < (((pb + 2) == RPT_PH) ? 2 : 1); ++rep_) { if (rep_) xcd_barrier(bar); RELANE();
            if (PHON(3)) {
                if (SUBON(0)) { pg8::Gemm g{P, (const bf16*)(ws + WS_WUQ + l * WUQ_STRIDE), nMall, 3, 384, NIN}; pg8::StaticOrder S; S.init(nMall, 3, F.G, F.bx, 384);
                  pg8::EpiQ E{Qb, SSQ, (const float*)(ws + WS_ROPE), (const float*)(ws + WS_ROPE) + 1024};
                  pg8::gemm_phase(ring, g, S, E); }
                if (SUBON(1)) { pg8::Gemm g{P + 384, (const bf16*)(ws + WS_WUKV + l * WUKV_STRIDE), 72, 4, 256, NIN}; pg8::StaticOrder S; S.init(72, 4, F.G, F.G - 1 - F.bx, 256);
                  pg8::EpiKV E{Kb, Vb, SSQ};
                  pg8::gemm_phase(ring, g, S, E); }
                if (SUBON(2)) qkv_rows_phase(F, l);
                if (SUBON(3)) zt_phase(F, l);
                if (l == 0) bias_phase(F); } }
        SEAM(pb + 2);
        if (PHASE(pb + 3)) for (int rep_ = 0; rep_ < (((pb + 3) == RPT_PH) ? 2 : 1); ++rep_) { if (rep_) xcd_barrier(bar); RELANE();
            if (PHON(4)) {
                const int NU = 256 + (l == 0 ? 32 : 0);
                for (int u = F.vcu; u < NU; u += F.G) {
                    if (u < 256) { const int bh = u >> 3, qb = u & 7, b = bh >> 2, h = bh & 3; const long q0 = (long)b * SL + qb * 256;
                        att::attn_unit(Qb + q0 * 768 + 192 * h, Kb + 192 * h, Vb + 128 * h, YCAT + q0 * 1024 + 128 * h, MLAT + CL * b, 4, SL * b, 36, F.ldsg);
                    } else { const int cu = u - 256, b = cu >> 2, h = cu & 3; const long q0 = MLAT + (long)CL * b;
                        att::attn_unit(Qb + q0 * 768 + 192 * h, Kb + 192 * h, Vb + 128 * h, YCAT + q0 * 1024 + 128 * h, (int)q0, 4, 0, 4, F.ldsg); }
                }
                { pg8::Gemm g{(const bf16*)(ws + WS_DFT), (const bf16*)(ws + WS_ZT), 8, 8, 4096, 4096}; FnetOrder S; S.G = F.G; S.c = F.vcu;
                  pg8::EpiFnet E{(bf16*)(ws + WS_YFP), 0, SL, 0.0027621358640099515f, (unsigned)(MT * 256)};
                  pg8::gemm_phase(ring, g, S, E); }
                if (l == 0) { pg8::Gemm g{(const bf16*)(ws + WS_DFTC), (const bf16*)(ws + WS_ZTC), 1, 8, 512, 512}; pg8::StaticOrder S; S.init(1, 8, F.G, (F.bx + 128) % F.G, 512);
                  pg8::EpiFnet E{(bf16*)(ws + WS_YFP), MLAT, CL, 0.0078125f, (unsigned)(MT * 256)};
                  pg8::gemm_phase(ring, g, S, E); } } }
        SEAM(pb + 3);
        if (PHASE(pb + 4)) for (int rep_ = 0; rep_ < (((pb + 4) == RPT_PH) ? 2 : 1); ++rep_) { if (rep_) xcd_barrier(bar); RELANE();
            if (PHON(5)) ycat_norm_phase(F, nMall * 256); }
        SEAM(pb + 4);
        if (PHASE(pb + 5)) for (int rep_ = 0; rep_ < (((pb + 5) == RPT_PH) ? 2 : 1); ++rep_) { if (rep_) xcd_barrier(bar); RELANE();
            if (PHON(6)) { pg8::Gemm g{YCAT, (const bf16*)(ws + WS_WOUT + l * WOUT_STRIDE), nMall, 4, 1024, 1024}; pg8::StaticOrder S; S.init(nMall, 4, F.G, F.bx, 1024);
                pg8::EpiRes E{XBL, XCTX, XBL, XCTX, MOD + (size_t)l * 9 * 6144, 2048,
                              XN, (float*)(ws + WS_SSX), inptr(F, I_N2G) + l * DM, MOD + (size_t)l * 9 * 6144, 4096, rep_ ? 0.f : 1.f};
                pg8::gemm_phase(ring, g, S, E); } }
        SEAM(pb + 5);
        if (PHASE(pb + 6)) for (int rep_ = 0; rep_ < (((pb + 6) == RPT_PH) ? 2 : 1); ++rep_) { if (rep_) xcd_barrier(bar); RELANE();
            }
        if (PHASE(pb + 7)) for (int rep_ = 0; rep_ < (((pb + 7) == RPT_PH) ? 2 : 1); ++rep_) { if (rep_) xcd_barrier(bar); RELANE();
            if (PHON(8)) { const int nM = 72 + (l == 0 ? 8 : 0);
                pg8::Gemm g{XN, (const bf16*)(ws + WS_WUP + l * WUP_STRIDE), nM, 22, 1024, 1024}; UpOrder S; S.init(nM, 22, F.G, F.bx, 1024);
                pg8::EpiUp E{ACT, inptr(F, I_FCW) + (size_t)l * 3 * FF, inptr(F, I_FCB) + (size_t)l * FF, (LAS float*)(F.lds + EPIX_OFF), (const float*)(ws + WS_SSX), (const float*)(ws + WS_UB) + (size_t)l * 9 * 5632};
                pg8::gemm_phase(ring, g, S, E); } }
        SEAM(pb + 7);
        if (PHASE(pb + 8)) for (int rep_ = 0; rep_ < (((pb + 8) == RPT_PH) ? 2 : 1); ++rep_) { if (rep_) xcd_barrier(bar); RELANE();
            if (PHON(6)) { pg8::Gemm g{ACT, (const bf16*)(ws + WS_WDOWN + l * WDOWN_STRIDE), nMall, 4, FF, FF}; pg8::StaticOrder S; S.init(nMall, 4, F.G, F.bx, FF);
                pg8::EpiRes E{XBL, XCTX, l == 0 ? XBL : XFIN, XCTX, MOD + (size_t)l * 9 * 6144, 5120,
                              l == 0 ? XN : nullptr, (float*)(ws + WS_SSX), inptr(F, I_N1G) + DM, MOD + (size_t)9 * 6144, 1024, rep_ ? 0.f : 1.f};
                pg8::gemm_phase(ring, g, S, E); } }
        SEAM(pb + 8);
    }
    if (PHASE(NPH - 1)) for (int rep_ = 0; rep_ < (((NPH - 1) == RPT_PH) ? 2 : 1); ++rep_) { if (rep_) xcd_barrier(bar); RELANE(); if (PHON(10)) final_norm_phase(F, XFIN, inptr(F, I_FING)); }
#undef PHASE
#undef SEAM
#undef RELANE
#undef MOD
#undef SSQ
#undef XN
#undef P
#undef Qb
#undef Kb
#undef Vb
#undef YCAT
#undef ACT
#undef XCTX
#undef XBL
#undef XFIN
}

extern "C" void kernel_launch(void* const* d_in, const int* in_sizes, int n_in, void* d_out, int out_size, void* d_ws, size_t ws_size, hipStream_t stream) {
    static int grid = 0;
    if (grid == 0) {
        if (n_in != 22 || out_size != MLAT * DM || ws_size < WS_END) { fprintf(stderr, "kernel_launch: unexpected shapes (n_in %d out %d ws %zu)\n", n_in, out_size, ws_size); grid = -1; return; }
        int dev = 0, cus = 0;
        if (hipGetDevice(&dev) != hipSuccess || hipDeviceGetAttribute(&cus, hipDeviceAttributeMultiprocessorCount, dev) != hipSuccess) { grid = -1; return; }
        if (hipFuncSetAttribute((const void*)mk_fwd, hipFuncAttributeMaxDynamicSharedMemorySize, LDS_BYTES) != hipSuccess) { fprintf(stderr, "kernel_launch: hipFuncSetAttribute failed\n"); grid = -1; return; }
        int per_cu = 0;
        if (hipOccupancyMaxActiveBlocksPerMultiprocessor(&per_cu, (const void*)mk_fwd, NWAVES * 64, LDS_BYTES) != hipSuccess || per_cu < 1) fprintf(stderr, "kernel_launch: occupancy query says %d\n", per_cu);
        (void)hipGetLastError();
        grid = cus;
    }
    if (grid < 0) return;
    if (hipMemsetAsync((char*)d_ws + WS_CTL, 0, CTL_ZERO_BYTES, stream) != hipSuccess) return;
    Args a{};
    for (int i = 0; i < 22; ++i) a.in[i] = (const float*)d_in[i];
    a.out = (float*)d_out; a.ws = (unsigned char*)d_ws;
#if MK_SPLIT
    for (int ph = 0; ph < NPH; ++ph) { a.ph_lo = ph; a.ph_hi = ph + 1; hipLaunchKernelGGL(mk_fwd, dim3(grid), dim3(NWAVES * 64), LDS_BYTES, stream, a); }
#else
    a.ph_lo = 0; a.ph_hi = NPH;
    hipLaunchKernelGGL(mk_fwd, dim3(grid), dim3(NWAVES * 64), LDS_BYTES, stream, a);
#endif
    const hipError_t le = hipPeekAtLastError();
    if (le != hipSuccess) fprintf(stderr, "kernel_launch: launch failed: %s\n", hipGetErrorName(le));
}
```

Measured before the change: 1.635 ms.

## Restructure epilogues: LDS prefetch, in-place residual stream, split-K ctx down-proj

New measurement: 1.526 ms. 1.07x faster.

```diff
diff --git a/kernel.hip b/kernel.hip
--- a/kernel.hip
+++ b/kernel.hip
@@ -74,6 +74,7 @@
                 for (int n = 0; n < 2; ++n) acc[a][b][m][n] = (f32x4){0.f, 0.f, 0.f, 0.f};
     bf16x8 At[4][2], B0[2][2], B1[2][2];
     const char* cA = (const char*)g.A + (ptrdiff_t)cur.arow * (ptrdiff_t)(lda * 2) + cur.kofs * 2; const char* cB = (const char*)g.Bt + (size_t)cur.pn * tstepB + cur.kofs * 2;
+    if constexpr (Epi::PREFETCH) E.prefetch(cur, wid, lane);
     PG8_STAGE(PG8_SB(0, 0), cB, voffB); PG8_STAGE(PG8_SB(0, 1), cB + hstepB, voffB); PG8_STAGE(PG8_SA(0, 0), cA, voffA); PG8_STAGE(PG8_SA(0, 1), cA + hstepA, voffA);
     if (wr == 1) PG8_BAR;
     PG8_WAIT_V(2); PG8_BAR;
@@ -100,6 +101,7 @@
         if (wr == 0) PG8_BAR;
         E(acc, cur, wr, wc, fr, fq);
         if (!has_next) break;
+        if constexpr (Epi::PREFETCH) E.prefetch(nxt, wid, lane);
 #pragma unroll
         for (int a = 0; a < 2; ++a)
 #pragma unroll
@@ -129,27 +131,44 @@
 constexpr float RMS_EPS = 1e-6f;
 template <class T> __device__ __forceinline__ T gld(const void* base, unsigned boff) { return *(const T*)((const char*)base + boff); }
 template <class T> __device__ __forceinline__ void gst(void* base, unsigned boff, T v) { *(T*)((char*)base + boff) = v; }
+constexpr int EX_XF = 0, EX_XL = 512, EX_CW = 1024, EX_RS = 1536, EX_BL = 1792, EX_SSX = 2304, EX_FLOATS = 6400;
+constexpr int MLAT_ = 16384;
+__device__ __forceinline__ void dma_ssx(const float* ssx, int arow, PG8_LAS float* xb, int wid, int lane) {
+#pragma unroll
+    for (int i = 0; i < 2; ++i) { const int ch = 2 * wid + i;
+        __builtin_amdgcn_global_load_lds((const unsigned*)((const char*)ssx + (ptrdiff_t)arow * 64 + ch * 1024 + lane * 16), (PG8_LAS unsigned*)(xb + EX_SSX + ch * 256), 16, 0, 0); }
+}
+__device__ __forceinline__ void rs_from_ssx(PG8_LAS float* xb, int t) {
+    if (t < 256) { const PG8_LAS f32x4* p = (const PG8_LAS f32x4*)(xb + EX_SSX + t * 16); const f32x4 a = p[0], b = p[1], c = p[2], d = p[3];
+        const float ss = (((a[0] + a[1]) + (a[2] + a[3])) + ((b[0] + b[1]) + (b[2] + b[3]))) + (((c[0] + c[1]) + (c[2] + c[3])) + ((d[0] + d[1]) + (d[2] + d[3])));
+        xb[EX_RS + t] = __builtin_amdgcn_rsqf(ss * (1.0f / 1024.0f) + RMS_EPS); }
+}
 
 struct EpiWin {
-    static constexpr bool PERM = true;
+    static constexpr bool PERM = true, PREFETCH = true;
     bf16_t* O; int ldc; float* ssq;
     const float* ssx; const float* pb;
+    PG8_LAS float* xb;
+    __device__ __forceinline__ void prefetch(const Unit& u, int wid, int lane) const {
+        if (ssx == nullptr) return;
+        dma_ssx(ssx, u.arow, xb, wid, lane);
+        if (wid == 0) __builtin_amdgcn_global_load_lds((const unsigned*)(pb + (u.pm < 64 ? (u.pm >> 3) : 8) * 2048 + u.pn * BM + lane * 4), (PG8_LAS unsigned*)(xb + EX_BL), 16, 0, 0);
+    }
     __device__ __forceinline__ void operator()(const f32x4 (&acc)[2][2][4][2], const Unit& u, int wr, int wc, int fr_in, int fq_in) const {
         int t_ = threadIdx.x; asm volatile("" : "+v"(t_)); const int fr = t_ & 15, fq = (t_ >> 4) & 3; (void)fr_in; (void)fq_in;
-        const int row0 = u.pm * BM + wr * 64 + fr; const int col0 = u.pn * BM + wc * 32 + 8 * fq;
+        const int row0 = u.pm * BM + wr * 64 + fr; const int col0 = u.pn * BM + wc * 32 + 8 * fq; const int tc0 = wc * 32 + 8 * fq;
         const bool fused = ssx != nullptr;
+        if (fused) { rs_from_ssx(xb, t_); asm volatile("s_waitcnt lgkmcnt(0)" ::: "memory"); __builtin_amdgcn_s_barrier(); asm volatile("" ::: "memory"); }
         f32x4 bv[2][2];
 #pragma unroll
         for (int bj = 0; bj < 2; ++bj)
 #pragma unroll
-            for (int n = 0; n < 2; ++n) bv[bj][n] = fused ? gld<f32x4>(pb, (unsigned)((u.pm < 64 ? (u.pm >> 3) : 8) * 2048 + col0 + bj * HALF + 4 * n) * 4u) : (f32x4){0.f, 0.f, 0.f, 0.f};
+            for (int n = 0; n < 2; ++n) bv[bj][n] = fused ? *(const PG8_LAS f32x4*)(xb + EX_BL + tc0 + bj * HALF + 4 * n) : (f32x4){0.f, 0.f, 0.f, 0.f};
 #pragma unroll
         for (int ai = 0; ai < 2; ++ai)
 #pragma unroll
-            for (int m = 0; m < 4; ++m) { const int row = row0 + ai * HALF + m * 16; const unsigned ob = ((unsigned)row * (unsigned)ldc + (unsigned)col0) * 2u;
-                float rs = 1.0f;
-                if (fused) { const f32x4 s4 = gld<f32x4>(ssx, ((unsigned)row * 16u + 4u * fq) * 4u); float ss = (s4[0] + s4[1]) + (s4[2] + s4[3]); ss += __shfl_xor(ss, 16); ss += __shfl_xor(ss, 32);
-                    rs = __builtin_amdgcn_rsqf(ss * (1.0f / 1024.0f) + RMS_EPS); }
+            for (int m = 0; m < 4; ++m) { const int tr = ai * HALF + wr * 64 + m * 16 + fr; const int row = u.pm * BM + tr; const unsigned ob = ((unsigned)row * (unsigned)ldc + (unsigned)col0) * 2u;
+                const float rs = fused ? xb[EX_RS + tr] : 1.0f;
 #pragma unroll
                 for (int bj = 0; bj < 2; ++bj) { const f32x4 v0 = acc[ai][bj][m][0] * rs + bv[bj][0], v1 = acc[ai][bj][m][1] * rs + bv[bj][1];
                     u32x4 w; w.x = cvt_pk_bf16(v0[0], v0[1]); w.y = cvt_pk_bf16(v0[2], v0[3]); w.z = cvt_pk_bf16(v1[0], v1[1]); w.w = cvt_pk_bf16(v1[2], v1[3]);
@@ -161,11 +180,13 @@
                         if (fq == 0) gst<float>(ssq, ((unsigned)row * 20u + hf * 4 + wc) * 4u, s);
                     } }
                 if (m & 1) asm volatile("" ::: "memory"); }
+        if (fused) { asm volatile("s_waitcnt lgkmcnt(0)" ::: "memory"); __builtin_amdgcn_s_barrier(); asm volatile("" ::: "memory"); }
+        (void)row0;
     }
 };
 
 struct EpiFold {
-    static constexpr bool PERM = true;
+    static constexpr bool PERM = true, PREFETCH = false;
     bf16_t* WinT; unsigned lstride;
     __device__ __forceinline__ void operator()(const f32x4 (&acc)[2][2][4][2], const Unit& u, int wr, int wc, int fr_in, int fq_in) const {
         int t_ = threadIdx.x; asm volatile("" : "+v"(t_)); const int fr = t_ & 15, fq = (t_ >> 4) & 3; (void)fr_in; (void)fq_in;
@@ -183,7 +204,7 @@
 };
 
 struct EpiQ {
-    static constexpr bool PERM = false;
+    static constexpr bool PERM = false, PREFETCH = false;
     bf16_t* Q; const float* ssq; const float* ropec; const float* ropes;
     __device__ __forceinline__ void operator()(const f32x4 (&acc)[2][2][4][2], const Unit& u, int wr, int wc, int fr_in, int fq_in) const {
         int t_ = threadIdx.x; asm volatile("" : "+v"(t_)); const int fr = t_ & 15, fq = (t_ >> 4) & 3; (void)fr_in; (void)fq_in;
@@ -210,7 +231,7 @@
 };
 
 struct EpiKV {
-    static constexpr bool PERM = true;
+    static constexpr bool PERM = true, PREFETCH = false;
     bf16_t* Kb; bf16_t* Vb; const float* ssq;
     __device__ __forceinline__ void operator()(const f32x4 (&acc)[2][2][4][2], const Unit& u, int wr, int wc, int fr_in, int fq_in) const {
         int t_ = threadIdx.x; asm volatile("" : "+v"(t_)); const int fr = t_ & 15, fq = (t_ >> 4) & 3; (void)fr_in; (void)fq_in;
@@ -232,7 +253,7 @@
 };
 
 struct EpiFnet {
-    static constexpr bool PERM = true;
+    static constexpr bool PERM = true, PREFETCH = false;
     bf16_t* Y; int rowbase, seqlen; float scale; unsigned slice_stride;
     __device__ __forceinline__ void operator()(const f32x4 (&acc)[2][2][4][2], const Unit& u, int wr, int wc, int fr_in, int fq_in) const {
         int t_ = threadIdx.x; asm volatile("" : "+v"(t_)); const int fr = t_ & 15, fq = (t_ >> 4) & 3; (void)fr_in; (void)fq_in;
@@ -249,84 +270,133 @@
     }
 };
 
-struct EpiRes {
-    static constexpr bool PERM = true;
-    const bf16_t* base_lat; const bf16_t* base_ctx; bf16_t* out_lat; bf16_t* out_ctx; const float* mod; int gofs;
-    bf16_t* xs; float* ssx; const float* ng; const float* scmod; int scofs;
+template <bool F32BASE> struct EpiRes {
+    static constexpr bool PERM = true, PREFETCH = false;
+    const float* base_lat; const float* base_ctx;
+    bf16_t* X; const float* mod; int gofs;
+    const float* png; const float* pscmod; int pscofs;
+    const float* ng; const float* scmod; int scofs; float* ssx;
     float gmul;
+    bf16_t* part;
     __device__ __forceinline__ void operator()(const f32x4 (&acc)[2][2][4][2], const Unit& u, int wr, int wc, int fr_in, int fq_in) const {
         int t_ = threadIdx.x; asm volatile("" : "+v"(t_)); const int fr = t_ & 15, fq = (t_ >> 4) & 3; (void)fr_in; (void)fq_in;
+        if (part != nullptr && u.pm >= 64) {
+            const int sl = u.kofs < 2304 ? u.kofs / 384 : 6 + (u.kofs - 2304) / 256;
+            const int prow0 = (u.pm - 64) * BM + wr * 64 + fr; const int pcol0 = u.pn * BM + wc * 32 + 8 * fq; bf16_t* pb_ = part + (size_t)sl * (2048u * 1024u);
+#pragma unroll
+            for (int ai = 0; ai < 2; ++ai)
+#pragma unroll
+                for (int m = 0; m < 4; ++m) { const unsigned off = ((unsigned)(prow0 + ai * HALF + m * 16) * 1024u + (unsigned)pcol0) * 2u;
+#pragma unroll
+                    for (int bj = 0; bj < 2; ++bj) { const f32x4 v0 = acc[ai][bj][m][0], v1 = acc[ai][bj][m][1];
+                        u32x4 w; w.x = cvt_pk_bf16(v0[0], v0[1]); w.y = cvt_pk_bf16(v0[2], v0[3]); w.z = cvt_pk_bf16(v1[0], v1[1]); w.w = cvt_pk_bf16(v1[2], v1[3]);
+                        gst<u32x4>(pb_, off + (unsigned)(bj * HALF) * 2u, w); } }
+            return;
+        }
         const bool lat = u.pm < 64; const int r = lat ? (u.pm >> 3) : 8;
-        const bf16_t* base = lat ? base_lat : base_ctx; bf16_t* out = lat ? out_lat : out_ctx;
+        constexpr bool f32base = F32BASE; const float* bf = lat ? base_lat : base_ctx;
         const float* gate = mod + r * 6144 + gofs;
-        const int row0 = (lat ? u.pm : u.pm - 64) * BM + wr * 64 + fr; const int col0 = u.pn * BM + wc * 32 + 8 * fq;
+        const int frow0 = (lat ? u.pm : u.pm - 64) * BM + wr * 64 + fr; const int col0 = u.pn * BM + wc * 32 + 8 * fq;
         const int grow0 = u.pm * BM + wr * 64 + fr;
-        const bool prod = xs != nullptr;
-        f32x4 gv[2][2], gs[2][2];
-#pragma unroll
-        for (int bj = 0; bj < 2; ++bj)
-#pragma unroll
-            for (int n = 0; n < 2; ++n) { const unsigned cb = (unsigned)(col0 + bj * HALF + n * 4) * 4u; gv[bj][n] = gld<f32x4>(gate, cb) * gmul;
-                gs[bj][n] = prod ? gld<f32x4>(ng, cb) * (gld<f32x4>(scmod, (unsigned)(r * 6144 + scofs) * 4u + cb) + 1.0f) : (f32x4){0.f, 0.f, 0.f, 0.f}; }
-#pragma unroll
-        for (int ai = 0; ai < 2; ++ai)
-#pragma unroll
-            for (int m = 0; m < 4; ++m) { const unsigned off = ((unsigned)(row0 + ai * HALF + m * 16) * 1024u + (unsigned)col0) * 2u;
-                const unsigned xoff = ((unsigned)(grow0 + ai * HALF + m * 16) * 1024u + (unsigned)col0) * 2u; float ss = 0.f;
-#pragma unroll
-                for (int bj = 0; bj < 2; ++bj) { const unsigned o2 = off + (unsigned)(bj * HALF) * 2u; const u32x4 bw = gld<u32x4>(base, o2);
-                    f32x4 x0, x1;
-                    x0[0] = __builtin_bit_cast(float, bw.x << 16); x0[1] = __builtin_bit_cast(float, bw.x & 0xffff0000u); x0[2] = __builtin_bit_cast(float, bw.y << 16); x0[3] = __builtin_bit_cast(float, bw.y & 0xffff0000u);
-                    x1[0] = __builtin_bit_cast(float, bw.z << 16); x1[1] = __builtin_bit_cast(float, bw.z & 0xffff0000u); x1[2] = __builtin_bit_cast(float, bw.w << 16); x1[3] = __builtin_bit_cast(float, bw.w & 0xffff0000u);
-                    x0 = x0 + gv[bj][0] * acc[ai][bj][m][0]; x1 = x1 + gv[bj][1] * acc[ai][bj][m][1];
-                    u32x4 w; w.x = cvt_pk_bf16(x0[0], x0[1]); w.y = cvt_pk_bf16(x0[2], x0[3]); w.z = cvt_pk_bf16(x1[0], x1[1]); w.w = cvt_pk_bf16(x1[2], x1[3]);
-                    gst<u32x4>(out, o2, w);
-                    if (prod) { ss += ((x0[0] * x0[0] + x0[1] * x0[1]) + (x0[2] * x0[2] + x0[3] * x0[3])) + ((x1[0] * x1[0] + x1[1] * x1[1]) + (x1[2] * x1[2] + x1[3] * x1[3]));
-                        const f32x4 h0 = x0 * gs[bj][0], h1 = x1 * gs[bj][1];
-                        u32x4 hw; hw.x = cvt_pk_bf16(h0[0], h0[1]); hw.y = cvt_pk_bf16(h0[2], h0[3]); hw.z = cvt_pk_bf16(h1[0], h1[1]); hw.w = cvt_pk_bf16(h1[2], h1[3]);
-                        gst<u32x4>(xs, xoff + (unsigned)(bj * HALF) * 2u, hw); } }
-                if (prod) { ss += __shfl_xor(ss, 16); ss += __shfl_xor(ss, 32); if (fq == 0) gst<float>(ssx, ((unsigned)(grow0 + ai * HALF + m * 16) * 16u + (unsigned)(4 * u.pn + wc)) * 4u, ss); }
-                if (m == 3) asm volatile("" ::: "memory"); }
+        const bool scaled = ng != nullptr;
+        float ss[8];
+#pragma unroll
+        for (int q = 0; q < 8; ++q) ss[q] = 0.f;
+#pragma unroll
+        for (int bj = 0; bj < 2; ++bj) {
+            f32x4 gv[2], gs[2], gp[2];
+#pragma unroll
+            for (int n = 0; n < 2; ++n) { const unsigned cb = (unsigned)(col0 + bj * HALF + n * 4) * 4u; gv[n] = gld<f32x4>(gate, cb) * gmul;
+                gs[n] = scaled ? gld<f32x4>(ng, cb) * (gld<f32x4>(scmod, (unsigned)(r * 6144 + scofs) * 4u + cb) + 1.0f) : (f32x4){1.f, 1.f, 1.f, 1.f};
+                if constexpr (!f32base) { const f32x4 d = gld<f32x4>(png, cb) * (gld<f32x4>(pscmod, (unsigned)(r * 6144 + pscofs) * 4u + cb) + 1.0f);
+                    gp[n] = (f32x4){__builtin_amdgcn_rcpf(d[0]), __builtin_amdgcn_rcpf(d[1]), __builtin_amdgcn_rcpf(d[2]), __builtin_amdgcn_rcpf(d[3])}; }
+                else gp[n] = (f32x4){1.f, 1.f, 1.f, 1.f}; }
+#pragma unroll
+            for (int ai = 0; ai < 2; ++ai) {
+                f32x4 x0[4], x1[4];
+#pragma unroll
+                for (int m = 0; m < 4; ++m) { const unsigned o2 = ((unsigned)(grow0 + ai * HALF + m * 16) * 1024u + (unsigned)(col0 + bj * HALF)) * 2u;
+                    const unsigned fo = ((unsigned)(frow0 + ai * HALF + m * 16) * 1024u + (unsigned)(col0 + bj * HALF)) * 4u;
+                    if constexpr (f32base) { x0[m] = gld<f32x4>(bf, fo); x1[m] = gld<f32x4>(bf, fo + 16u); }
+                    else { const u32x4 bw = gld<u32x4>(X, o2); x0[m] = __builtin_bit_cast(f32x4, (u32x4){bw.x << 16, bw.x & 0xffff0000u, bw.y << 16, bw.y & 0xffff0000u});
+                        x1[m] = __builtin_bit_cast(f32x4, (u32x4){bw.z << 16, bw.z & 0xffff0000u, bw.w << 16, bw.w & 0xffff0000u}); } }
+                asm volatile("" ::: "memory");
+#pragma unroll
+                for (int m = 0; m < 4; ++m) { const unsigned o2 = ((unsigned)(grow0 + ai * HALF + m * 16) * 1024u + (unsigned)(col0 + bj * HALF)) * 2u;
+                    f32x4 y0 = x0[m], y1 = x1[m];
+                    if constexpr (!f32base) { y0 = y0 * gp[0]; y1 = y1 * gp[1]; }
+                    y0 = y0 + gv[0] * acc[ai][bj][m][0]; y1 = y1 + gv[1] * acc[ai][bj][m][1];
+                    ss[ai * 4 + m] += ((y0[0] * y0[0] + y0[1] * y0[1]) + (y0[2] * y0[2] + y0[3] * y0[3])) + ((y1[0] * y1[0] + y1[1] * y1[1]) + (y1[2] * y1[2] + y1[3] * y1[3]));
+                    asm volatile("" : "+v"(ss[ai * 4 + m]));
+                    const f32x4 h0 = y0 * gs[0], h1 = y1 * gs[1];
+                    u32x4 hw; hw.x = cvt_pk_bf16(h0[0], h0[1]); hw.y = cvt_pk_bf16(h0[2], h0[3]); hw.z = cvt_pk_bf16(h1[0], h1[1]); hw.w = cvt_pk_bf16(h1[2], h1[3]);
+                    gst<u32x4>(X, o2, hw); }
+                asm volatile("" ::: "memory"); }
+        }
+        if (scaled) {
+#pragma unroll
+            for (int q = 0; q < 8; ++q) { float s = ss[q]; s += __shfl_xor(s, 16); s += __shfl_xor(s, 32);
+                if (fq == 0) gst<float>(ssx, ((unsigned)(grow0 + (q >> 2) * HALF + (q & 3) * 16) * 16u + (unsigned)(4 * u.pn + wc)) * 4u, s); } }
     }
 };
 
-struct UnitUp : Unit { int seq0, seq1, olo, ohi; };
+#ifndef DPP_UP
+#define DPP_UP 0x121
+#define DPP_DN 0x12F
+#endif
+struct UnitUp : Unit { int nrows; };
 struct EpiUp {
-    static constexpr bool PERM = true;
+    static constexpr bool PERM = true, PREFETCH = true;
     bf16_t* act; const float* cw; const float* cb; PG8_LAS float* xb;
     const float* ssx; const float* ub;
+    __device__ __forceinline__ void prefetch(const UnitUp& u, int wid, int lane) const {
+        dma_ssx(ssx, u.arow, xb, wid, lane);
+        { const int arr = wid >> 1, half = wid & 1; const float* src = (arr < 3 ? cw + arr * 2816 : cb) + u.pn * HALF + half * 64 + lane;
+          __builtin_amdgcn_global_load_lds((const unsigned*)src, (PG8_LAS unsigned*)(xb + EX_CW + arr * 128 + half * 64), 4, 0, 0); }
+        if (wid < 2) { const int a0 = u.arow < 0 ? 0 : u.arow; const int b0 = a0 >= MLAT_ ? 8 : (a0 >> 11); const int bb_ = b0 + wid > 8 ? 8 : b0 + wid;
+            __builtin_amdgcn_global_load_lds((const unsigned*)(ub + bb_ * 5632 + u.pn * BM + lane * 4), (PG8_LAS unsigned*)(xb + EX_BL + wid * 256), 16, 0, 0); }
+    }
     __device__ __forceinline__ void operator()(f32x4 (&acc)[2][2][4][2], const UnitUp& u, int wr, int wc, int fr_in, int fq_in) const {
         int t_ = threadIdx.x; asm volatile("" : "+v"(t_)); const int fr = t_ & 15, fq = (t_ >> 4) & 3; (void)fr_in; (void)fq_in;
         const int lane = fq * 16 + fr;
         const int ccol = wc * 32 + 8 * fq;
         const int gc = u.pn * HALF + ccol;
-        PG8_LAS float* CW = xb + 1024;
-        const float cwld = (t_ < 384) ? gld<float>(cw, (unsigned)((t_ >> 7) * 2816 + u.pn * HALF + (t_ & 127)) * 4u) : gld<float>(cb, (unsigned)(u.pn * HALF + (t_ & 127)) * 4u);
-        { const int bidx = (u.pm < 72) ? (u.pm / 9) : 8; const unsigned ubb = (unsigned)(bidx * 5632 + u.pn * BM + ccol) * 4u;
-          const f32x4 ug0 = gld<f32x4>(ub, ubb), ug1 = gld<f32x4>(ub, ubb + 16), uv0 = gld<f32x4>(ub, ubb + HALF * 4), uv1 = gld<f32x4>(ub, ubb + HALF * 4 + 16);
+        PG8_LAS float* CW = xb + EX_CW;
+        rs_from_ssx(xb, t_);
+        asm volatile("s_waitcnt lgkmcnt(0)" ::: "memory"); __builtin_amdgcn_s_barrier(); asm volatile("" ::: "memory");
+        unsigned rowflags;
+        { unsigned pmask = 0u;
+          const int a0 = u.arow < 0 ? 0 : u.arow, e0 = u.arow + 255;
+          const int seam = (a0 >= MLAT_) ? (1 << 30) : (((a0 >> 11) + 1) << 11);
+          const bool straddle = e0 >= seam;
+          const PG8_LAS float* bl = xb + EX_BL + ccol;
+          const f32x4 ug0 = *(const PG8_LAS f32x4*)(bl), ug1 = *(const PG8_LAS f32x4*)(bl + 4), uv0 = *(const PG8_LAS f32x4*)(bl + HALF), uv1 = *(const PG8_LAS f32x4*)(bl + HALF + 4);
 #pragma unroll
           for (int ai = 0; ai < 2; ++ai)
 #pragma unroll
-            for (int m = 0; m < 4; ++m) { const int g = u.arow + ai * HALF + wr * 64 + m * 16 + fr; const bool ok = (g >= u.seq0) && (g < u.seq1);
-                const int gcl = g < 0 ? 0 : g;
-                const f32x4 s4 = gld<f32x4>(ssx, ((unsigned)gcl * 16u + 4u * fq) * 4u); float ss = (s4[0] + s4[1]) + (s4[2] + s4[3]); ss += __shfl_xor(ss, 16); ss += __shfl_xor(ss, 32);
-                const float rs = __builtin_amdgcn_rsqf(ss * (1.0f / 1024.0f) + RMS_EPS);
-                f32x4 a0 = acc[ai][0][m][0] * rs + ug0, a1 = acc[ai][0][m][1] * rs + ug1;
-#pragma unroll
-                for (int e2 = 0; e2 < 4; ++e2) { a0[e2] = ok ? a0[e2] : 0.f; a1[e2] = ok ? a1[e2] : 0.f; }
-                acc[ai][0][m][0] = a0; acc[ai][0][m][1] = a1;
-                acc[ai][1][m][0] = acc[ai][1][m][0] * rs + uv0; acc[ai][1][m][1] = acc[ai][1][m][1] * rs + uv1;
-                if (m & 1) asm volatile("" ::: "memory"); } }
-        PG8_LAS float* XF = xb; PG8_LAS float* XL = xb + 512;
+            for (int m = 0; m < 4; ++m) { const int tr = ai * HALF + wr * 64 + m * 16 + fr; const int g = u.arow + tr;
+                const int pos = g < MLAT_ ? (g & 2047) : ((g - MLAT_) & 255); const int last = g < MLAT_ ? 2047 : 255;
+                if (pos == 0) pmask |= 1u << (4 * ai + m); if (pos == last) pmask |= 256u << (4 * ai + m);
+                const float rs = xb[EX_RS + tr];
+                acc[ai][0][m][0] = acc[ai][0][m][0] * rs + ug0; acc[ai][0][m][1] = acc[ai][0][m][1] * rs + ug1;
+                acc[ai][1][m][0] = acc[ai][1][m][0] * rs + uv0; acc[ai][1][m][1] = acc[ai][1][m][1] * rs + uv1; }
+          if (straddle) {
+              const f32x4 dg0 = *(const PG8_LAS f32x4*)(bl + 256) - ug0, dg1 = *(const PG8_LAS f32x4*)(bl + 260) - ug1, dv0 = *(const PG8_LAS f32x4*)(bl + 256 + HALF) - uv0, dv1 = *(const PG8_LAS f32x4*)(bl + 260 + HALF) - uv1;
+#pragma unroll
+              for (int ai = 0; ai < 2; ++ai)
+#pragma unroll
+                for (int m = 0; m < 4; ++m) { const int g = u.arow + ai * HALF + wr * 64 + m * 16 + fr; const float sel = (g >= seam) ? 1.0f : 0.0f;
+                    acc[ai][0][m][0] += dg0 * sel; acc[ai][0][m][1] += dg1 * sel; acc[ai][1][m][0] += dv0 * sel; acc[ai][1][m][1] += dv1 * sel; } }
+          rowflags = pmask; }
+        PG8_LAS float* XF = xb + EX_XF; PG8_LAS float* XL = xb + EX_XL;
         const bool isF = (fr == 0), isL = (fr == 15);
 #pragma unroll
         for (int ai = 0; ai < 2; ++ai) { const int blk = 2 * ai + wr;
             f32x4 s0, s1;
 #pragma unroll
             for (int e = 0; e < 4; ++e) { s0[e] = isF ? acc[ai][0][0][0][e] : acc[ai][0][3][0][e]; s1[e] = isF ? acc[ai][0][0][1][e] : acc[ai][0][3][1][e]; }
-            PG8_LAS float* dst = xb + (isF ? 0 : 512) + blk * 128 + ccol;
+            PG8_LAS float* dst = xb + (isF ? EX_XF : EX_XL) + blk * 128 + ccol;
             if (isF || isL) { *(PG8_LAS f32x4*)dst = s0; *(PG8_LAS f32x4*)(dst + 4) = s1; } }
-        CW[t_] = cwld;
         asm volatile("s_waitcnt lgkmcnt(0)" ::: "memory"); __builtin_amdgcn_s_barrier(); asm volatile("" ::: "memory");
         const int lup = (lane & 48) | ((lane - 1) & 15), ldn = (lane & 48) | ((lane + 1) & 15);
 #pragma unroll
@@ -349,7 +419,8 @@
                         up[m] = __shfl(tu, lup); dn[m] = __shfl(td, ldn); }
                     float rr[4];
 #pragma unroll
-                    for (int m = 0; m < 4; ++m) { const float cv = w0[e] * up[m] + w1[e] * cur[m] + w2[e] * dn[m] + bb[e];
+                    for (int m = 0; m < 4; ++m) { const float upv = ((rowflags >> (4 * ai + m)) & 1u) ? 0.f : up[m], dnv = ((rowflags >> (8 + 4 * ai + m)) & 1u) ? 0.f : dn[m];
+                        const float cv = w0[e] * upv + w1[e] * cur[m] + w2[e] * dnv + bb[e];
                         const float sg = cv * __builtin_amdgcn_rcpf(1.0f + __expf(-cv));
                         rr[m] = sg * acc[ai][1][m][n][e]; }
                     asm volatile("" : "+v"(rr[0]), "+v"(rr[1]), "+v"(rr[2]), "+v"(rr[3]));
@@ -359,7 +430,7 @@
             }
 #pragma unroll
             for (int m = 0; m < 4; ++m) { const int tr = ai * HALF + wr * 64 + m * 16 + fr; const int g = u.arow + tr;
-                if (tr >= u.olo && tr <= u.ohi && g < u.seq1) { const f32x4 v0 = acc[ai][0][m][0], v1 = acc[ai][0][m][1];
+                if (tr >= 1 && tr <= 254 && g < u.nrows) { const f32x4 v0 = acc[ai][0][m][0], v1 = acc[ai][0][m][1];
                     u32x4 w; w.x = cvt_pk_bf16(v0[0], v0[1]); w.y = cvt_pk_bf16(v0[2], v0[3]); w.z = cvt_pk_bf16(v1[0], v1[1]); w.w = cvt_pk_bf16(v1[2], v1[3]);
                     gst<u32x4>(act, ((unsigned)g * 2816u + (unsigned)gc) * 2u, w); } }
             asm volatile("" ::: "memory");
@@ -566,6 +637,7 @@
 constexpr size_t WS_YFP = WS_P + 36 * MiB;
 constexpr size_t WS_K = 185 * MiB;
 constexpr size_t WS_V = 212 * MiB;
+constexpr size_t WS_CPART = 212 * MiB;
 constexpr size_t WS_ZT = 230 * MiB;
 constexpr size_t WS_ZTC = WS_ZT + 16 * MiB;
 constexpr size_t WS_SSX = 250 * MiB;
@@ -579,8 +651,8 @@
 
 constexpr int RING_OFF = 0, RING_BYTES = 131072;
 constexpr int LDSCTL_OFF = RING_BYTES, MISC_OFF = LDSCTL_OFF + 320, PTR_OFF = LDSCTL_OFF + 512, EPIX_OFF = LDSCTL_OFF + 1024;
-constexpr int LDS_BYTES = 147456;
-static_assert(EPIX_OFF + 4096 <= LDS_BYTES, "LDS map");
+constexpr int LDS_BYTES = 163840;
+static_assert(EPIX_OFF + 6400 * 4 <= LDS_BYTES, "LDS map");
 
 #define GAS __attribute__((address_space(1)))
 #define LAS __attribute__((address_space(3)))
@@ -798,27 +870,31 @@
     }
 }
 
-__device__ __forceinline__ void norm_mod_phase(Frame& F, const float* src_lat, const float* src_ctx, int nrows, const float* g, const float* mod  , int shofs, int scofs, bf16* xb_lat, bf16* xb_ctx) {
+__device__ __forceinline__ void norm_mod_phase(Frame& F, const float* src_lat, const float* src_ctx, int nrows, const float* g, const float* mod  , int shofs, int scofs) {
     bf16* XN = (bf16*)(F.ws + WS_XN);
     const int gw = F.vcu * NWAVES + F.wave, NGW = F.G * NWAVES;
-    for (int row = gw; row < nrows; row += NGW) {
-        const float* xr = row < MLAT ? src_lat + (size_t)row * DM : src_ctx + (size_t)(row - MLAT) * DM;
-        const int r = row < MLAT ? (row >> 11) : 8;
-        const float* sh = mod + r * 6144 + shofs; const float* sc = mod + r * 6144 + scofs;
-        f32x4 v[4]; float ss = 0.f;
-#pragma unroll
-        for (int j = 0; j < 4; ++j) { v[j] = *(const f32x4*)(xr + 256 * j + 4 * F.lane); ss += (v[j][0] * v[j][0] + v[j][1] * v[j][1]) + (v[j][2] * v[j][2] + v[j][3] * v[j][3]); }
-        const float rstd = 1.0f / sqrtf(wave_sum(ss) * (1.0f / DM) + EPS);
-        bf16* xb = row < MLAT ? xb_lat + (size_t)row * DM : xb_ctx + (size_t)(row - MLAT) * DM;
-#pragma unroll
-        for (int j = 0; j < 4; ++j) { const int c = 256 * j + 4 * F.lane; const f32x4 gg = *(const f32x4*)(g + c), s1 = *(const f32x4*)(sc + c), s0 = *(const f32x4*)(sh + c);
-            const f32x4 h = (v[j] * rstd) * gg * (s1 + 1.0f) + s0;
-            v2u o; o.x = pk2(h[0], h[1]); o.y = pk2(h[2], h[3]); *(GAS v2u*)(XN + (size_t)row * DM + c) = o;
-            v2u xo; xo.x = pk2(v[j][0], v[j][1]); xo.y = pk2(v[j][2], v[j][3]); *(GAS v2u*)(xb + c) = xo; }
+    constexpr int R = 3;
+    for (int row0 = gw; row0 < nrows; row0 += R * NGW) {
+        f32x4 v[R][4];
+#pragma unroll
+        for (int q = 0; q < R; ++q) { const int row = row0 + q * NGW; if (row < nrows) { const float* xr = row < MLAT ? src_lat + (size_t)row * DM : src_ctx + (size_t)(row - MLAT) * DM;
+#pragma unroll
+            for (int j = 0; j < 4; ++j) v[q][j] = *(const f32x4*)(xr + 256 * j + 4 * F.lane); } }
+#pragma unroll
+        for (int q = 0; q < R; ++q) { const int row = row0 + q * NGW; if (row < nrows) {
+            const int r = row < MLAT ? (row >> 11) : 8;
+            const float* sh = mod + r * 6144 + shofs; const float* sc = mod + r * 6144 + scofs; float ss = 0.f;
+#pragma unroll
+            for (int j = 0; j < 4; ++j) ss += (v[q][j][0] * v[q][j][0] + v[q][j][1] * v[q][j][1]) + (v[q][j][2] * v[q][j][2] + v[q][j][3] * v[q][j][3]);
+            const float rstd = 1.0f / sqrtf(wave_sum(ss) * (1.0f / DM) + EPS);
+#pragma unroll
+            for (int j = 0; j < 4; ++j) { const int c = 256 * j + 4 * F.lane; const f32x4 gg = *(const f32x4*)(g + c), s1 = *(const f32x4*)(sc + c), s0 = *(const f32x4*)(sh + c);
+                const f32x4 h = (v[q][j] * rstd) * gg * (s1 + 1.0f) + s0;
+                v2u o; o.x = pk2(h[0], h[1]); o.y = pk2(h[2], h[3]); *(GAS v2u*)(XN + (size_t)row * DM + c) = o; } } }
     }
 }
 __device__ __forceinline__ void qkv_rows_phase(Frame& F, int l) {
-    const bf16* P = (const bf16*)(F.ws + WS_P); bf16* Kb = (bf16*)(F.ws + WS_K); bf16* YC = (bf16*)(F.ws + WS_YC);
+    const bf16* P = (const bf16*)(F.ws + WS_P); bf16* Kb = (bf16*)(F.ws + WS_K); bf16* YC = (bf16*)F.out + (size_t)MT * 768;
     const float* RC = (const float*)(F.ws + WS_ROPE); const float* RS = RC + 1024;
     const float* scw = inptr(F, I_SCW) + l * 3 * 256; const float* scb = inptr(F, I_SCB) + l * 256;
     const int gw = F.vcu * NWAVES + F.wave, NGW = F.G * NWAVES;
@@ -880,40 +956,75 @@
     }
 }
 __device__ __forceinline__ void ycat_norm_phase(Frame& F, int nrows) {
-    bf16* Y = (bf16*)(F.ws + WS_YCAT); const bf16* YC = (const bf16*)(F.ws + WS_YC); const bf16* YFP = (const bf16*)(F.ws + WS_YFP);
+    bf16* Y = (bf16*)(F.ws + WS_YCAT); const bf16* YC = (const bf16*)F.out + (size_t)MT * 768; const bf16* YFP = (const bf16*)(F.ws + WS_YFP);
     const int gw = F.vcu * NWAVES + F.wave, NGW = F.G * NWAVES;
-    for (int row = gw; row < nrows; row += NGW) {
-        bf16* yr = Y + (size_t)row * 1024;
-        const v4u a = *(const GAS v4u*)(yr + 8 * F.lane); const v2u c = *(const GAS v2u*)(YC + (size_t)row * 256 + 4 * F.lane);
-        const int nsl = row < MLAT ? 4 : 1;
-        float av[8], fv[4] = {0.f, 0.f, 0.f, 0.f}, cv[4];
-        for (int s = 0; s < nsl; ++s) { const v2u f = *(const GAS v2u*)(YFP + ((size_t)s * MT + row) * 256 + 4 * F.lane);
-            fv[0] += bf2f(f.x & 0xffffu); fv[1] += bf2f(f.x >> 16); fv[2] += bf2f(f.y & 0xffffu); fv[3] += bf2f(f.y >> 16); }
-        av[0] = bf2f(a.x & 0xffffu); av[1] = bf2f(a.x >> 16); av[2] = bf2f(a.y & 0xffffu); av[3] = bf2f(a.y >> 16); av[4] = bf2f(a.z & 0xffffu); av[5] = bf2f(a.z >> 16); av[6] = bf2f(a.w & 0xffffu); av[7] = bf2f(a.w >> 16);
-        cv[0] = bf2f(c.x & 0xffffu); cv[1] = bf2f(c.x >> 16); cv[2] = bf2f(c.y & 0xffffu); cv[3] = bf2f(c.y >> 16);
-        float sa = 0.f, sf = 0.f, sc = 0.f;
-#pragma unroll
-        for (int e = 0; e < 8; ++e) sa += av[e] * av[e];
-#pragma unroll
-        for (int e = 0; e < 4; ++e) { sf += fv[e] * fv[e]; sc += cv[e] * cv[e]; }
-        const float ra = 1.0f / sqrtf(wave_sum(sa) * (1.0f / 512.0f) + EPS), rf = 1.0f / sqrtf(wave_sum(sf) * (1.0f / 256.0f) + EPS), rc = 1.0f / sqrtf(wave_sum(sc) * (1.0f / 256.0f) + EPS);
-        v4u oa; oa.x = pk2(av[0] * ra, av[1] * ra); oa.y = pk2(av[2] * ra, av[3] * ra); oa.z = pk2(av[4] * ra, av[5] * ra); oa.w = pk2(av[6] * ra, av[7] * ra);
-        v2u of; of.x = pk2(fv[0] * rf, fv[1] * rf); of.y = pk2(fv[2] * rf, fv[3] * rf);
-        v2u oc; oc.x = pk2(cv[0] * rc, cv[1] * rc); oc.y = pk2(cv[2] * rc, cv[3] * rc);
-        *(GAS v4u*)(yr + 8 * F.lane) = oa; *(GAS v2u*)(yr + 512 + 4 * F.lane) = of; *(GAS v2u*)(yr + 768 + 4 * F.lane) = oc;
+    constexpr int R = 2;
+    for (int row0 = gw; row0 < nrows; row0 += R * NGW) {
+        v4u a[R]; v2u c[R]; v2u f[R][4];
+#pragma unroll
+        for (int q = 0; q < R; ++q) { const int row = row0 + q * NGW; if (row < nrows) { a[q] = *(const GAS v4u*)(Y + (size_t)row * 1024 + 8 * F.lane); c[q] = *(const GAS v2u*)(YC + (size_t)row * 256 + 4 * F.lane);
+            const bool lat = row < MLAT;
+#pragma unroll
+            for (int s = 0; s < 4; ++s) f[q][s] = (s == 0 || lat) ? *(const GAS v2u*)(YFP + ((size_t)s * MT + row) * 256 + 4 * F.lane) : (v2u){0u, 0u}; } }
+#pragma unroll
+        for (int q = 0; q < R; ++q) { const int row = row0 + q * NGW; if (row < nrows) { bf16* yr = Y + (size_t)row * 1024;
+            float av[8], fv[4] = {0.f, 0.f, 0.f, 0.f}, cv[4];
+#pragma unroll
+            for (int s = 0; s < 4; ++s) { fv[0] += bf2f(f[q][s].x & 0xffffu); fv[1] += bf2f(f[q][s].x >> 16); fv[2] += bf2f(f[q][s].y & 0xffffu); fv[3] += bf2f(f[q][s].y >> 16); }
+            av[0] = bf2f(a[q].x & 0xffffu); av[1] = bf2f(a[q].x >> 16); av[2] = bf2f(a[q].y & 0xffffu); av[3] = bf2f(a[q].y >> 16); av[4] = bf2f(a[q].z & 0xffffu); av[5] = bf2f(a[q].z >> 16); av[6] = bf2f(a[q].w & 0xffffu); av[7] = bf2f(a[q].w >> 16);
+            cv[0] = bf2f(c[q].x & 0xffffu); cv[1] = bf2f(c[q].x >> 16); cv[2] = bf2f(c[q].y & 0xffffu); cv[3] = bf2f(c[q].y >> 16);
+            float sa = 0.f, sf = 0.f, sc = 0.f;
+#pragma unroll
+            for (int e = 0; e < 8; ++e) sa += av[e] * av[e];
+#pragma unroll
+            for (int e = 0; e < 4; ++e) { sf += fv[e] * fv[e]; sc += cv[e] * cv[e]; }
+            const float ra = 1.0f / sqrtf(wave_sum(sa) * (1.0f / 512.0f) + EPS), rf = 1.0f / sqrtf(wave_sum(sf) * (1.0f / 256.0f) + EPS), rc = 1.0f / sqrtf(wave_sum(sc) * (1.0f / 256.0f) + EPS);
+            v4u oa; oa.x = pk2(av[0] * ra, av[1] * ra); oa.y = pk2(av[2] * ra, av[3] * ra); oa.z = pk2(av[4] * ra, av[5] * ra); oa.w = pk2(av[6] * ra, av[7] * ra);
+            v2u of; of.x = pk2(fv[0] * rf, fv[1] * rf); of.y = pk2(fv[2] * rf, fv[3] * rf);
+            v2u oc; oc.x = pk2(cv[0] * rc, cv[1] * rc); oc.y = pk2(cv[2] * rc, cv[3] * rc);
+            *(GAS v4u*)(yr + 8 * F.lane) = oa; *(GAS v2u*)(yr + 512 + 4 * F.lane) = of; *(GAS v2u*)(yr + 768 + 4 * F.lane) = oc; } }
+    }
+}
+__device__ __forceinline__ void ctx_combine_phase(Frame& F, const float* g2  , const float* g1n  ) {
+    const bf16* PART = (const bf16*)(F.ws + WS_CPART); bf16* XNp = (bf16*)(F.ws + WS_XN); float* SSXp = (float*)(F.ws + WS_SSX);
+    const float* mod0 = (const float*)(F.ws + WS_MOD) + 8 * 6144; const float* mod1 = mod0 + 9 * 6144;
+    const int gw = F.vcu * NWAVES + F.wave, NGW = F.G * NWAVES;
+    for (int row = gw; row < MCTX; row += NGW) {
+        float ss = 0.f; bf16* xr = XNp + (size_t)(MLAT + row) * DM;
+#pragma unroll
+        for (int j = 0; j < 4; ++j) { const int c = 256 * j + 4 * F.lane; const v2u xw = *(const GAS v2u*)(xr + c);
+            f32x4 x; x[0] = bf2f(xw.x & 0xffffu); x[1] = bf2f(xw.x >> 16); x[2] = bf2f(xw.y & 0xffffu); x[3] = bf2f(xw.y >> 16);
+            const f32x4 gp = *(const f32x4*)(g2 + c) * (*(const f32x4*)(mod0 + 4096 + c) + 1.0f);
+            x[0] = x[0] / gp[0]; x[1] = x[1] / gp[1]; x[2] = x[2] / gp[2]; x[3] = x[3] / gp[3];
+            f32x4 s = {0.f, 0.f, 0.f, 0.f};
+#pragma unroll
+            for (int k = 0; k < 8; ++k) { const v2u pw = *(const GAS v2u*)(PART + ((size_t)k * MCTX + row) * DM + c); s[0] += bf2f(pw.x & 0xffffu); s[1] += bf2f(pw.x >> 16); s[2] += bf2f(pw.y & 0xffffu); s[3] += bf2f(pw.y >> 16); }
+            x = x + *(const f32x4*)(mod0 + 5120 + c) * s;
+            ss += (x[0] * x[0] + x[1] * x[1]) + (x[2] * x[2] + x[3] * x[3]);
+            const f32x4 h = x * (*(const f32x4*)(g1n + c)) * (*(const f32x4*)(mod1 + 1024 + c) + 1.0f);
+            v2u ho; ho.x = pk2(h[0], h[1]); ho.y = pk2(h[2], h[3]); *(GAS v2u*)(xr + c) = ho; }
+        ss = wave_sum(ss);
+        if (F.lane < 16) SSXp[(size_t)(MLAT + row) * 16 + F.lane] = F.lane == 0 ? ss : 0.f;
     }
 }
 __device__ __forceinline__ void final_norm_phase(Frame& F, const bf16* xf, const float* g) {
     const int gw = F.vcu * NWAVES + F.wave, NGW = F.G * NWAVES;
-    for (int row = gw; row < MLAT; row += NGW) {
-        const bf16* xr = xf + (size_t)row * DM; float* orow = F.out + (size_t)row * DM;
-        f32x4 v[4]; float ss = 0.f;
-#pragma unroll
-        for (int j = 0; j < 4; ++j) { const v2u w = *(const GAS v2u*)(xr + 256 * j + 4 * F.lane); v[j][0] = bf2f(w.x & 0xffffu); v[j][1] = bf2f(w.x >> 16); v[j][2] = bf2f(w.y & 0xffffu); v[j][3] = bf2f(w.y >> 16);
-            ss += (v[j][0] * v[j][0] + v[j][1] * v[j][1]) + (v[j][2] * v[j][2] + v[j][3] * v[j][3]); }
-        const float rstd = 1.0f / sqrtf(wave_sum(ss) * (1.0f / DM) + EPS);
-#pragma unroll
-        for (int j = 0; j < 4; ++j) { const int c = 256 * j + 4 * F.lane; const f32x4 gg = *(const f32x4*)(g + c); *(f32x4*)(orow + c) = (v[j] * rstd) * gg; }
+    constexpr int R = 4;
+    for (int row0 = gw; row0 < MLAT; row0 += R * NGW) {
+        v2u w[R][4];
+#pragma unroll
+        for (int q = 0; q < R; ++q) { const int row = row0 + q * NGW; if (row < MLAT) {
+#pragma unroll
+            for (int j = 0; j < 4; ++j) w[q][j] = *(const GAS v2u*)(xf + (size_t)row * DM + 256 * j + 4 * F.lane); } }
+#pragma unroll
+        for (int q = 0; q < R; ++q) { const int row = row0 + q * NGW; if (row < MLAT) { float* orow = F.out + (size_t)row * DM;
+            f32x4 v[4]; float ss = 0.f;
+#pragma unroll
+            for (int j = 0; j < 4; ++j) { v[j][0] = bf2f(w[q][j].x & 0xffffu); v[j][1] = bf2f(w[q][j].x >> 16); v[j][2] = bf2f(w[q][j].y & 0xffffu); v[j][3] = bf2f(w[q][j].y >> 16);
+                ss += (v[j][0] * v[j][0] + v[j][1] * v[j][1]) + (v[j][2] * v[j][2] + v[j][3] * v[j][3]); }
+            const float rstd = 1.0f / sqrtf(wave_sum(ss) * (1.0f / DM) + EPS);
+#pragma unroll
+            for (int j = 0; j < 4; ++j) { const int c = 256 * j + 4 * F.lane; const f32x4 gg = *(const f32x4*)(g + c); *(f32x4*)(orow + c) = (v[j] * rstd) * gg; } } }
     }
 }
 #ifndef PHMASK
@@ -923,15 +1034,24 @@
 #ifndef SUBMASK
 #define SUBMASK 0xFF
 #endif
-#define SUBON(x) (((SUBMASK) >> (x)) & 1)
+#define SUBON(x) (rep_ == 0 || (((SUBMASK) >> (x)) & 1))
 struct UpOrder : pg8::StaticOrder {
-    typedef pg8::UnitUp UnitT;
+    typedef pg8::UnitUp UnitT; int nrows;
     __device__ __forceinline__ bool next(int i, pg8::UnitUp& u) const {
         if (!next_mn(i, u.pm, u.pn)) return false;
-        u.kofs = 0; u.nt = ntk;
-        if (u.pm < 72) { const int b = u.pm / 9, j = u.pm % 9; u.arow = SL * b + 254 * j - 1; u.seq0 = SL * b; u.seq1 = SL * b + SL; u.olo = 1; u.ohi = 254; }
-        else { const int b = u.pm - 72; u.arow = MLAT + CL * b; u.seq0 = u.arow; u.seq1 = u.arow + CL; u.olo = 0; u.ohi = 255; }
+        u.kofs = 0; u.nt = ntk; u.arow = 254 * u.pm - 1; u.nrows = nrows;
         return true;
+    }
+};
+
+struct DownOrder0 : pg8::StaticOrder {
+    typedef pg8::Unit UnitT;
+    __device__ __forceinline__ bool next(int i, pg8::Unit& u) const {
+        if (i == 0) { if (!next_mn(0, u.pm, u.pn)) return false; u.arow = u.pm * 256; u.kofs = 0; u.nt = ntk; return true; }
+        if (i > 1) return false;
+        const int L = c; if (L >= 256) return false;
+        const int t = L >> 3, s = L & 7; u.pm = 64 + (t >> 2); u.pn = t & 3; u.arow = u.pm * 256;
+        u.kofs = (s < 6 ? 6 * s : 36 + 4 * (s - 6)) * 64; u.nt = s < 6 ? 6 : 4; return true;
     }
 };
 
@@ -962,7 +1082,7 @@
 #define SSQ ((float*)(ws + WS_SSQ))
 #define XN ((bf16*)(ws + WS_XN))
 #define P ((bf16*)(ws + WS_P))
-#define Qb ((bf16*)(ws + WS_Q))
+#define Qb ((bf16*)F.out)
 #define Kb ((bf16*)(ws + WS_K))
 #define Vb ((bf16*)(ws + WS_V))
 #define YCAT ((bf16*)(ws + WS_YCAT))
@@ -992,11 +1112,11 @@
             if (l == 0) { pg8::Gemm g{(const bf16*)(ws + WS_CST), (const bf16*)(ws + WS_WF), 2, 8, 256, 256}; pg8::StaticOrder S; S.init(2, 8, F.G, F.bx, 256);
                 pg8::EpiFold E{(bf16*)(ws + WS_WIN), (unsigned)(WIN_STRIDE / 2)};
                 pg8::gemm_phase(ring, g, S, E); RELANE(); }
-            if (PHON(1) && l == 0) norm_mod_phase(F, inptr(F, I_X), inptr(F, I_CTX), MT, inptr(F, I_N1G), MOD, 0, 1024, XBL, XCTX); }
+            if (PHON(1) && l == 0) norm_mod_phase(F, inptr(F, I_X), inptr(F, I_CTX), MT, inptr(F, I_N1G), MOD, 0, 1024); }
         if (l == 0) SEAM(pb + 0);
         if (PHASE(pb + 1)) for (int rep_ = 0; rep_ < (((pb + 1) == RPT_PH) ? 2 : 1); ++rep_) { if (rep_) xcd_barrier(bar); RELANE();
             if (PHON(2)) { pg8::Gemm g{XN, (const bf16*)(ws + WS_WIN + l * WIN_STRIDE), 72, 8, 1024, 1024}; pg8::StaticOrder S; S.init(72, 8, F.G, F.bx, 1024);
-                pg8::EpiWin E{P, NIN, SSQ, l == 1 ? (const float*)(ws + WS_SSX) : nullptr, (const float*)(ws + WS_PB) + 9 * 2048};
+                pg8::EpiWin E{P, NIN, SSQ, l == 1 ? (const float*)(ws + WS_SSX) : nullptr, (const float*)(ws + WS_PB) + 9 * 2048, (LAS float*)(F.lds + EPIX_OFF)};
                 pg8::gemm_phase(ring, g, S, E); } }
         SEAM(pb + 1);
         if (PHASE(pb + 2)) for (int rep_ = 0; rep_ < (((pb + 2) == RPT_PH) ? 2 : 1); ++rep_) { if (rep_) xcd_barrier(bar); RELANE();
@@ -1009,7 +1129,7 @@
                   pg8::gemm_phase(ring, g, S, E); }
                 if (SUBON(2)) qkv_rows_phase(F, l);
                 if (SUBON(3)) zt_phase(F, l);
-                if (l == 0) bias_phase(F); } }
+                if (l == 0 && SUBON(4)) bias_phase(F); } }
         SEAM(pb + 2);
         if (PHASE(pb + 3)) for (int rep_ = 0; rep_ < (((pb + 3) == RPT_PH) ? 2 : 1); ++rep_) { if (rep_) xcd_barrier(bar); RELANE();
             if (PHON(4)) {
@@ -1032,26 +1152,32 @@
         SEAM(pb + 4);
         if (PHASE(pb + 5)) for (int rep_ = 0; rep_ < (((pb + 5) == RPT_PH) ? 2 : 1); ++rep_) { if (rep_) xcd_barrier(bar); RELANE();
             if (PHON(6)) { pg8::Gemm g{YCAT, (const bf16*)(ws + WS_WOUT + l * WOUT_STRIDE), nMall, 4, 1024, 1024}; pg8::StaticOrder S; S.init(nMall, 4, F.G, F.bx, 1024);
-                pg8::EpiRes E{XBL, XCTX, XBL, XCTX, MOD + (size_t)l * 9 * 6144, 2048,
-                              XN, (float*)(ws + WS_SSX), inptr(F, I_N2G) + l * DM, MOD + (size_t)l * 9 * 6144, 4096, rep_ ? 0.f : 1.f};
-                pg8::gemm_phase(ring, g, S, E); } }
+                if (l == 0) { pg8::EpiRes<true> E{inptr(F, I_X), inptr(F, I_CTX), XN, MOD, 2048, nullptr, nullptr, 0, inptr(F, I_N2G), MOD, 4096, (float*)(ws + WS_SSX), rep_ ? 0.f : 1.f, nullptr};
+                    pg8::gemm_phase(ring, g, S, E); }
+                else { pg8::EpiRes<false> E{nullptr, nullptr, XN, MOD + (size_t)9 * 6144, 2048, inptr(F, I_N1G) + DM, MOD + (size_t)9 * 6144, 1024, inptr(F, I_N2G) + DM, MOD + (size_t)9 * 6144, 4096, (float*)(ws + WS_SSX), rep_ ? 0.f : 1.f, nullptr};
+                    pg8::gemm_phase(ring, g, S, E); } } }
         SEAM(pb + 5);
         if (PHASE(pb + 6)) for (int rep_ = 0; rep_ < (((pb + 6) == RPT_PH) ? 2 : 1); ++rep_) { if (rep_) xcd_barrier(bar); RELANE();
             }
         if (PHASE(pb + 7)) for (int rep_ = 0; rep_ < (((pb + 7) == RPT_PH) ? 2 : 1); ++rep_) { if (rep_) xcd_barrier(bar); RELANE();
-            if (PHON(8)) { const int nM = 72 + (l == 0 ? 8 : 0);
-                pg8::Gemm g{XN, (const bf16*)(ws + WS_WUP + l * WUP_STRIDE), nM, 22, 1024, 1024}; UpOrder S; S.init(nM, 22, F.G, F.bx, 1024);
+            if (PHON(8)) { const int nrows = (l == 0) ? MT : MLAT; const int nM = (nrows + 253) / 254;
+                pg8::Gemm g{XN, (const bf16*)(ws + WS_WUP + l * WUP_STRIDE), nM, 22, 1024, 1024}; UpOrder S; S.init(nM, 22, F.G, F.bx, 1024); S.nrows = nrows;
                 pg8::EpiUp E{ACT, inptr(F, I_FCW) + (size_t)l * 3 * FF, inptr(F, I_FCB) + (size_t)l * FF, (LAS float*)(F.lds + EPIX_OFF), (const float*)(ws + WS_SSX), (const float*)(ws + WS_UB) + (size_t)l * 9 * 5632};
                 pg8::gemm_phase(ring, g, S, E); } }
         SEAM(pb + 7);
         if (PHASE(pb + 8)) for (int rep_ = 0; rep_ < (((pb + 8) == RPT_PH) ? 2 : 1); ++rep_) { if (rep_) xcd_barrier(bar); RELANE();
-            if (PHON(6)) { pg8::Gemm g{ACT, (const bf16*)(ws + WS_WDOWN + l * WDOWN_STRIDE), nMall, 4, FF, FF}; pg8::StaticOrder S; S.init(nMall, 4, F.G, F.bx, FF);
-                pg8::EpiRes E{XBL, XCTX, l == 0 ? XBL : XFIN, XCTX, MOD + (size_t)l * 9 * 6144, 5120,
-                              l == 0 ? XN : nullptr, (float*)(ws + WS_SSX), inptr(F, I_N1G) + DM, MOD + (size_t)9 * 6144, 1024, rep_ ? 0.f : 1.f};
-                pg8::gemm_phase(ring, g, S, E); } }
+            if (PHON(6)) {
+                if (l == 0) { pg8::Gemm g{ACT, (const bf16*)(ws + WS_WDOWN), 64, 4, FF, FF}; DownOrder0 S; S.init(64, 4, F.G, F.bx, FF);
+                    pg8::EpiRes<false> E{nullptr, nullptr, XN, MOD, 5120, inptr(F, I_N2G), MOD, 4096, inptr(F, I_N1G) + DM, MOD + (size_t)9 * 6144, 1024, (float*)(ws + WS_SSX), rep_ ? 0.f : 1.f, (bf16*)(ws + WS_CPART)};
+                    pg8::gemm_phase(ring, g, S, E);
+                    xcd_barrier(bar); RELANE();
+                    ctx_combine_phase(F, inptr(F, I_N2G), inptr(F, I_N1G) + DM);
+                } else { pg8::Gemm g{ACT, (const bf16*)(ws + WS_WDOWN + WDOWN_STRIDE), 64, 4, FF, FF}; pg8::StaticOrder S; S.init(64, 4, F.G, F.bx, FF);
+                    pg8::EpiRes<false> E{nullptr, nullptr, XN, MOD + (size_t)9 * 6144, 5120, inptr(F, I_N2G) + DM, MOD + (size_t)9 * 6144, 4096, nullptr, nullptr, 0, nullptr, 1.f, nullptr};
+                    pg8::gemm_phase(ring, g, S, E); } } }
         SEAM(pb + 8);
     }
-    if (PHASE(NPH - 1)) for (int rep_ = 0; rep_ < (((NPH - 1) == RPT_PH) ? 2 : 1); ++rep_) { if (rep_) xcd_barrier(bar); RELANE(); if (PHON(10)) final_norm_phase(F, XFIN, inptr(F, I_FING)); }
+    if (PHASE(NPH - 1)) for (int rep_ = 0; rep_ < (((NPH - 1) == RPT_PH) ? 2 : 1); ++rep_) { if (rep_) xcd_barrier(bar); RELANE(); if (PHON(10)) final_norm_phase(F, XN, inptr(F, I_FING)); }
 #undef PHASE
 #undef SEAM
 #undef RELANE
```
